# Kernel optimization log

Measured on AMD Instinct MI355X. Metric: run time of the kernel, lower is better.

## Reference

```python
"""Hybrid bidirectional encoder layer (parallel gated branches), applied to two request batches with shared weights.

Inputs:  x_prompt (BATCH, SEQ, D_MODEL), x_sample (DEC_BATCH, DEC_SEQ, D_MODEL), per-layer weights stacked on a leading DEPTH axis,
         one T5 relative-position bias table (T5_BUCKETS, H_B) shared by all layers.
Outputs: (y_prompt (BATCH, SEQ, D_MODEL), y_sample (DEC_BATCH, DEC_SEQ, D_MODEL)).

Per layer: h = RMSNorm(x); one combined input projection h @ w_in is partitioned into
  branch A: 2-D neighbourhood attention (q,k,v) + SiLU gate path z_a
  branch B: windowed grouped-query attention with sink logit + T5 bias (q,k,v) + SiLU gate path z_b
  merge gates g_a, g_b (per channel, D_MODEL wide)
Each branch output is multiplied by silu(z), projected to D_MODEL, the two are merged as
sigmoid(g_a)*A + sigmoid(g_b)*B, and one output projection w_out writes back to the residual stream.
"""
import math
import jax, jax.numpy as jnp
from jax import lax
import numpy as np

D_MODEL = 1024
BATCH = 8
SEQ = 4096
DEPTH = 1
DEC_BATCH = 8
DEC_SEQ = 8192

HEAD_DIM = 64
H_A = 8
H_B = 8
KVH_B = 2
G_B = H_B // KVH_B
W_A = H_A * HEAD_DIM
W_B = H_B * HEAD_DIM
W_KV_B = KVH_B * HEAD_DIM
GRID_W = 64
NA_ROWS = 8
NA_COLS = 16
WINDOW = 128
BLOCK = 128
T5_BUCKETS = 32
T5_MAX_DIST = 128
EPS = 1e-6
SPLITS = (W_A, W_A, W_A, W_A, W_B, W_KV_B, W_KV_B, W_B, D_MODEL, D_MODEL)
D_IN = sum(SPLITS)


def rmsnorm(x, g):
    xf = x.astype(jnp.float32)
    y = xf * lax.rsqrt(jnp.mean(xf * xf, axis=-1, keepdims=True) + EPS)
    return (y * g.astype(jnp.float32)).astype(x.dtype)


def t5_bucket(rel):
    """Bidirectional T5 bucket of relative position rel = key_pos - query_pos."""
    half = T5_BUCKETS // 2
    max_exact = half // 2
    n = jnp.abs(rel)
    large = max_exact + (jnp.log(jnp.maximum(n, 1).astype(jnp.float32) / max_exact)
                         / math.log(T5_MAX_DIST / max_exact) * (half - max_exact)).astype(jnp.int32)
    large = jnp.minimum(large, half - 1)
    return jnp.where(rel > 0, half, 0) + jnp.where(n < max_exact, n, large)


def neighbourhood_attention(q, k, v, rpb):
    """2-D neighbourhood attention on the (ROWS, GRID_W) token grid.
    q, k, v: (B, L, H_A, HEAD_DIM) (already QK-normed); rpb: (H_A, 2*NA_ROWS-1, 2*NA_COLS-1).
    Each query attends to the kr x NA_COLS clamped window of grid neighbours. Returns (B, L, W_A)."""
    B, L, H, dh = q.shape
    rows = L // GRID_W
    kr = min(NA_ROWS, rows)
    qg = q.reshape(B, rows, GRID_W, H, dh)
    kg = k.reshape(B, rows, GRID_W, H, dh)
    vg = v.reshape(B, rows, GRID_W, H, dh)
    col = np.arange(GRID_W)
    cs = np.clip(col - NA_COLS // 2, 0, GRID_W - NA_COLS)
    cidx = cs[:, None] + np.arange(NA_COLS)[None, :]
    dc_idx = (cidx - col[:, None]) + (NA_COLS - 1)
    scale = 1.0 / math.sqrt(dh)

    def row_step(args):
        r, q_r = args
        rs = jnp.clip(r - kr // 2, 0, rows - kr)
        k_rows = lax.dynamic_slice_in_dim(kg, rs, kr, axis=1)
        v_rows = lax.dynamic_slice_in_dim(vg, rs, kr, axis=1)
        k_n = k_rows[:, :, cidx]
        v_n = v_rows[:, :, cidx]
        dr_idx = rs + jnp.arange(kr) - r + (NA_ROWS - 1)
        bias = rpb[:, dr_idx[None, :, None], dc_idx[:, None, :]]
        s = jnp.einsum('bqhd,brqchd->bhqrc', q_r, k_n).astype(jnp.float32) * scale
        s = s + bias[None].astype(jnp.float32)
        p = jax.nn.softmax(s.reshape(B, H, GRID_W, kr * NA_COLS), axis=-1)
        p = p.reshape(B, H, GRID_W, kr, NA_COLS).astype(v.dtype)
        return jnp.einsum('bhqrc,brqchd->bqhd', p, v_n)

    q_rows = jnp.moveaxis(qg, 1, 0)
    out = lax.map(row_step, (jnp.arange(rows), q_rows))
    return jnp.moveaxis(out, 0, 1).reshape(B, L, H * dh)


def window_gqa_attention(q, k, v, t5_table, sink):
    """Bidirectional windowed GQA (|i-j| <= WINDOW) in banded blocks, T5 bias, per-head sink logit.
    q: (B, L, H_B, dh), k, v: (B, L, KVH_B, dh); t5_table: (T5_BUCKETS, H_B); sink: (H_B,). Returns (B, L, W_B)."""
    B, L, H, dh = q.shape
    nb = L // BLOCK
    pad = ((0, 0), (BLOCK, BLOCK), (0, 0), (0, 0))
    kp = jnp.pad(k, pad).reshape(B, nb + 2, BLOCK, KVH_B, dh)
    vp = jnp.pad(v, pad).reshape(B, nb + 2, BLOCK, KVH_B, dh)
    kb = jnp.concatenate([kp[:, :-2], kp[:, 1:-1], kp[:, 2:]], axis=2)
    vb = jnp.concatenate([vp[:, :-2], vp[:, 1:-1], vp[:, 2:]], axis=2)
    qb = q.reshape(B, nb, BLOCK, KVH_B, G_B, dh)
    scale = 1.0 / math.sqrt(dh)
    s = jnp.einsum('bnqkgd,bnskd->bnkgqs', qb, kb).astype(jnp.float32) * scale
    sidx = jnp.arange(3 * BLOCK)
    rel = sidx[None, :] - BLOCK - jnp.arange(BLOCK)[:, None]
    key_pos = jnp.arange(nb)[:, None] * BLOCK + sidx[None, :] - BLOCK
    mask = (jnp.abs(rel) <= WINDOW)[None] & ((key_pos >= 0) & (key_pos < L))[:, None, :]
    bias = jnp.transpose(t5_table[t5_bucket(rel)], (2, 0, 1)).reshape(KVH_B, G_B, BLOCK, 3 * BLOCK)
    s = s + bias[None, None].astype(jnp.float32)
    s = jnp.where(mask[None, :, None, None], s, jnp.float32(-1e30))
    sink_l = jnp.broadcast_to(sink.astype(jnp.float32).reshape(1, 1, KVH_B, G_B, 1, 1),
                              s.shape[:-1] + (1,))
    p = jax.nn.softmax(jnp.concatenate([s, sink_l], axis=-1), axis=-1)[..., :-1].astype(v.dtype)
    o = jnp.einsum('bnkgqs,bnskd->bnqkgd', p, vb)
    return o.reshape(B, L, H * dh)


def encoder_layer(x, norm_g, w_in, qn_a, kn_a, rpb_a, qn_b, kn_b, sink_b, w_o_a, w_o_b, w_out, t5_table):
    B, L, D = x.shape
    h = rmsnorm(x, norm_g)
    proj = h @ w_in
    qa, ka, va, za, qb, kb, vb, zb, ga, gb = jnp.split(proj, np.cumsum(SPLITS)[:-1], axis=-1)
    qa = rmsnorm(qa.reshape(B, L, H_A, HEAD_DIM), qn_a)
    ka = rmsnorm(ka.reshape(B, L, H_A, HEAD_DIM), kn_a)
    va = va.reshape(B, L, H_A, HEAD_DIM)
    oa = neighbourhood_attention(qa, ka, va, rpb_a) * jax.nn.silu(za)
    oa = oa @ w_o_a
    qb = rmsnorm(qb.reshape(B, L, H_B, HEAD_DIM), qn_b)
    kb = rmsnorm(kb.reshape(B, L, KVH_B, HEAD_DIM), kn_b)
    vb = vb.reshape(B, L, KVH_B, HEAD_DIM)
    ob = window_gqa_attention(qb, kb, vb, t5_table, sink_b) * jax.nn.silu(zb)
    ob = ob @ w_o_b
    merged = jax.nn.sigmoid(ga) * oa + jax.nn.sigmoid(gb) * ob
    return x + merged @ w_out


def setup_inputs(seed: int = 0) -> dict:
    key = jax.random.key(seed)
    ks = jax.random.split(key, 16)
    f32 = jnp.float32
    nrm = lambda k, shape, s: jax.random.normal(k, shape, f32) * s
    return {
        "x_prompt": nrm(ks[0], (BATCH, SEQ, D_MODEL), 1.0),
        "x_sample": nrm(ks[1], (DEC_BATCH, DEC_SEQ, D_MODEL), 1.0),
        "norm_g": 1.0 + nrm(ks[2], (DEPTH, D_MODEL), 0.02),
        "w_in": nrm(ks[3], (DEPTH, D_MODEL, D_IN), D_MODEL ** -0.5),
        "qn_a": 1.0 + nrm(ks[4], (DEPTH, HEAD_DIM), 0.02),
        "kn_a": 1.0 + nrm(ks[5], (DEPTH, HEAD_DIM), 0.02),
        "rpb_a": nrm(ks[6], (DEPTH, H_A, 2 * NA_ROWS - 1, 2 * NA_COLS - 1), 0.1),
        "qn_b": 1.0 + nrm(ks[7], (DEPTH, HEAD_DIM), 0.02),
        "kn_b": 1.0 + nrm(ks[8], (DEPTH, HEAD_DIM), 0.02),
        "sink_b": nrm(ks[9], (DEPTH, H_B), 0.5),
        "w_o_a": nrm(ks[10], (DEPTH, W_A, D_MODEL), W_A ** -0.5),
        "w_o_b": nrm(ks[11], (DEPTH, W_B, D_MODEL), W_B ** -0.5),
        "w_out": nrm(ks[12], (DEPTH, D_MODEL, D_MODEL), D_MODEL ** -0.5),
        "t5_table": nrm(ks[13], (T5_BUCKETS, H_B), 0.1),
    }


def reference(x_prompt, x_sample, norm_g, w_in, qn_a, kn_a, rpb_a, qn_b, kn_b, sink_b,
              w_o_a, w_o_b, w_out, t5_table):
    y_prompt = x_prompt
    y_sample = x_sample
    for l in range(DEPTH):
        params = (norm_g[l], w_in[l], qn_a[l], kn_a[l], rpb_a[l], qn_b[l], kn_b[l], sink_b[l],
                  w_o_a[l], w_o_b[l], w_out[l], t5_table)
        y_prompt = encoder_layer(y_prompt, *params)
        y_sample = encoder_layer(y_sample, *params)
    return (y_prompt, y_sample)
```

## Files before the change

kernel.hip:

```cpp
#include <hip/hip_runtime.h>
#include <cstdio>
#include <cstdint>
namespace pg8 {
#define PG8_LAS __attribute__((address_space(3)))
typedef unsigned short bf16_t;
typedef short bf16x8 __attribute__((ext_vector_type(8)));
typedef float f32x4 __attribute__((ext_vector_type(4)));
typedef unsigned u32x4 __attribute__((ext_vector_type(4)));
typedef int i32x4 __attribute__((ext_vector_type(4)));
constexpr int BM = 256, BK = 64, HALF = 128, HTB = HALF * BK * 2  , STAGE_BYTES = 8 * HTB, NXCD = 8, WGM = 8;

__host__ __device__ __forceinline__ int lds_byte(int r, int c) { const int st = (r >> 4) * 2 + (c >> 5), rr = r & 15, cc = c & 31, ob = rr * 64 + cc * 2; return st * 1024 + (ob ^ (((ob >> 9) & 1) << 5)); }
__host__ __device__ __forceinline__ void stage_rc(int b, int& R, int& C) { const int st = b / 1024, sb = b % 1024, swz = sb ^ (((sb >> 9) & 1) << 5); R = (st >> 1) * 16 + swz / 64; C = (st & 1) * 32 + (swz % 64) / 2; }
__host__ __device__ __forceinline__ int perm32(int rho) { const int n = rho >> 4, i = rho & 15; return 8 * (i >> 2) + 4 * n + (i & 3); }

struct Unit { int pm, pn, kh; };
struct Gemm { const bf16_t* A; const bf16_t* Bt; int lda, ldb, K; };

struct StaticOrder {
    int nM, nN, nwg, G, c, ks;
    __host__ __device__ void init(int M, int N, int G_, int c_, int ks_ = 1) { nM = M / BM; nN = N / BM; nwg = nM * nN; G = G_; c = c_; ks = ks_; }
    __host__ __device__ bool next(int i, Unit& u) const {
        const int it = (ks == 2) ? (i >> 1) : i; u.kh = (ks == 2) ? (i & 1) : 0;
        const long L = (long)it * G + c; if (L >= nwg) return false;
        int wgid = (int)L; { const int q = nwg / NXCD, r = nwg % NXCD, xcd = wgid % NXCD, off = wgid / NXCD; wgid = (xcd < r ? xcd * (q + 1) : r * (q + 1) + (xcd - r) * q) + off; }
        const int nig = WGM * nN, gid = wgid / nig, fm = gid * WGM, gsz = (nM - fm) < WGM ? (nM - fm) : WGM;
        u.pm = fm + ((wgid % nig) % gsz); u.pn = (wgid % nig) / gsz; return true;
    }
    __device__ __forceinline__ void a_ready(const Unit&) const {}
    __device__ __forceinline__ void done(const Unit&) const {}
};

__device__ __forceinline__ unsigned cvt_pk_bf16(float lo, float hi) { unsigned r; asm volatile("v_cvt_pk_bf16_f32 %0, %1, %2" : "=v"(r) : "v"(lo), "v"(hi)); return r; }
__device__ __forceinline__ float bf_lo(unsigned w) { return __uint_as_float(w << 16); }
__device__ __forceinline__ float bf_hi(unsigned w) { return __uint_as_float(w & 0xffff0000u); }
__device__ __forceinline__ float sigmoidf_(float v) { return __builtin_amdgcn_rcpf(1.0f + __builtin_amdgcn_exp2f(-1.4426950408889634f * v)); }

constexpr float C2 = 0.125f * 1.4426950408889634f;
constexpr float LOG2E = 1.4426950408889634f;

__device__ __forceinline__ void swap8(u32x4& a, u32x4& b, bool up) {
    const u32x4 send = up ? a : b; u32x4 recv;
#pragma unroll
    for (int k = 0; k < 4; ++k) recv[k] = (unsigned)__builtin_amdgcn_mov_dpp((int)send[k], 0x128, 0xf, 0xf, false);
    const u32x4 first = up ? recv : a, second = up ? b : recv; a = first; b = second;
}
__device__ __forceinline__ void swap8f(f32x4& a, f32x4& b, bool up) { u32x4 x = __builtin_bit_cast(u32x4, a), y = __builtin_bit_cast(u32x4, b); swap8(x, y, up); a = __builtin_bit_cast(f32x4, x); b = __builtin_bit_cast(f32x4, y); }

__device__ __forceinline__ void proj_rows(f32x4 (&v)[2][2], bool norm, float sc, const f32x4 (&wv)[2][2], bf16_t* rowp, size_t ld, bool up) {
    if (norm) {
        float ss = 0.f;
#pragma unroll
        for (int bj = 0; bj < 2; ++bj)
#pragma unroll
            for (int n = 0; n < 2; ++n) { const f32x4 x = v[bj][n]; ss += (x[0] * x[0] + x[1] * x[1]) + (x[2] * x[2] + x[3] * x[3]); }
        ss += __shfl_xor(ss, 16); ss += __shfl_xor(ss, 32);
        const float rs = __builtin_amdgcn_rsqf(ss * (1.0f / 64.0f) + 1e-6f) * sc;
#pragma unroll
        for (int bj = 0; bj < 2; ++bj)
#pragma unroll
            for (int n = 0; n < 2; ++n) v[bj][n] = v[bj][n] * rs * wv[bj][n];
    }
    u32x4 o0, o1;
    o0.x = cvt_pk_bf16(v[0][0][0], v[0][0][1]); o0.y = cvt_pk_bf16(v[0][0][2], v[0][0][3]); o0.z = cvt_pk_bf16(v[0][1][0], v[0][1][1]); o0.w = cvt_pk_bf16(v[0][1][2], v[0][1][3]);
    o1.x = cvt_pk_bf16(v[1][0][0], v[1][0][1]); o1.y = cvt_pk_bf16(v[1][0][2], v[1][0][3]); o1.z = cvt_pk_bf16(v[1][1][0], v[1][1][1]); o1.w = cvt_pk_bf16(v[1][1][2], v[1][1][3]);
    swap8(o0, o1, up);
    __builtin_nontemporal_store(o0, (u32x4*)rowp); __builtin_nontemporal_store(o1, (u32x4*)(rowp + (size_t)8 * ld));
}
struct EpiProjI8 {
    static constexpr bool PERM = true, AFTER_DRAIN = false;
    bf16_t *QA, *KA, *VA, *ZA, *QB, *KVB, *ZB; unsigned char* G8; const PG8_LAS float* wL; const float* rowscale; const PG8_LAS float* csL; PG8_LAS float* rsL;
    struct Pre {};
    __device__ __forceinline__ void preload(Pre&, const Unit& u, int wr, int wc, int fr, int fq) const {
        if (wr == 0 && wc == 0) __builtin_amdgcn_global_load_lds((const unsigned*)(rowscale + u.pm * BM + (fq * 16 + fr) * 4), (PG8_LAS unsigned*)rsL, 16, 0, 0);
    }
    __device__ __forceinline__ static float sum_fq(float x) {
        { auto rr = __builtin_amdgcn_permlane16_swap(__float_as_uint(x), __float_as_uint(x), false, false); x = __uint_as_float(rr[0]) + __uint_as_float(rr[1]); }
        { auto rr = __builtin_amdgcn_permlane32_swap(__float_as_uint(x), __float_as_uint(x), false, false); x = __uint_as_float(rr[0]) + __uint_as_float(rr[1]); }
        return x;
    }
    __device__ __forceinline__ void operator()(const f32x4 (&acc)[2][2][4][2], const Unit& u, int wr, int wc, int fr, int fq, const Pre&) const {
        const int pn = u.pn;
        const bool up = (fr & 8) != 0;
        float rs[8];
#pragma unroll
        for (int g = 0; g < 8; ++g) rs[g] = rsL[(g >> 2) * HALF + wr * 64 + (g & 3) * 16 + fr];
        f32x4 csv[2][2];
#pragma unroll
        for (int bj = 0; bj < 2; ++bj)
#pragma unroll
            for (int n = 0; n < 2; ++n) csv[bj][n] = *(const PG8_LAS f32x4*)(csL + pn * BM + wc * 64 + 32 * bj + 8 * fq + 4 * n);
        if (pn >= 13) {
            unsigned char* gp = G8 + (size_t)(u.pm * 8 + (pn - 13)) * 65536 + (size_t)(((wr * 4 + wc) * 64) + fq * 16 + fr) * 16;
#pragma unroll
            for (int bj = 0; bj < 2; ++bj)
#pragma unroll
                for (int n = 0; n < 2; ++n) csv[bj][n] = csv[bj][n] * -LOG2E;
#pragma unroll
            for (int g = 0; g < 8; ++g) {
                const float rsc = rs[g];
                u32x4 o;
#pragma unroll
                for (int bj = 0; bj < 2; ++bj)
#pragma unroll
                    for (int n = 0; n < 2; ++n) {
                        f32x4 x = __builtin_convertvector(__builtin_bit_cast(i32x4, acc[g >> 2][bj][g & 3][n]), f32x4) * (csv[bj][n] * rsc);
#pragma unroll
                        for (int i = 0; i < 4; ++i) x[i] = __builtin_amdgcn_exp2f(x[i]);
                        x = x + 1.0f;
#pragma unroll
                        for (int i = 0; i < 4; ++i) x[i] = __builtin_amdgcn_rcpf(x[i]);
                        x = x * 255.0f + 0.5f;
                        o[bj * 2 + n] = (unsigned)x[0] | ((unsigned)x[1] << 8) | ((unsigned)x[2] << 16) | ((unsigned)x[3] << 24); }
                __builtin_nontemporal_store(o, (u32x4*)(gp + g * 8192));
            }
            return;
        }
        bf16_t* base; int ld = 512, coff; int w = 64; bool norm = false; float sc = 1.0f;
        if (pn < 2)        { base = QA;  coff = pn * 256;        norm = true; w = 0; sc = C2; }
        else if (pn < 4)   { base = KA;  coff = (pn - 2) * 256;  norm = true; w = 64; }
        else if (pn < 6)   { base = VA;  coff = (pn - 4) * 256; }
        else if (pn < 8)   { base = ZA;  coff = (pn - 6) * 256; }
        else if (pn < 10)  { base = QB;  coff = (pn - 8) * 256;  norm = true; w = 128; sc = C2; }
        else if (pn == 10) { base = KVB; ld = 256; coff = 0;     norm = wc < 2; w = 192; }
        else               { base = ZB;  coff = (pn - 11) * 256; }
        const int col0 = coff + wc * 64 + 8 * fq + (up ? 32 : 0);
        const size_t ldz = (size_t)ld;
        bf16_t* const p0 = base + (size_t)(u.pm * BM + wr * 64 + (fr & 7)) * ldz + col0;
        f32x4 wv[2][2];
#pragma unroll
        for (int bj = 0; bj < 2; ++bj)
#pragma unroll
            for (int n = 0; n < 2; ++n) wv[bj][n] = *(const PG8_LAS f32x4*)(wL + w + 32 * bj + 8 * fq + 4 * n) * sc;
#pragma unroll
        for (int g = 0; g < 8; ++g) {
            const float r = rs[g];
            f32x4 v[2][2];
            if (norm) {
#pragma unroll
                for (int bj = 0; bj < 2; ++bj)
#pragma unroll
                    for (int n = 0; n < 2; ++n) v[bj][n] = __builtin_convertvector(__builtin_bit_cast(i32x4, acc[g >> 2][bj][g & 3][n]), f32x4) * csv[bj][n];
                f32x4 s4 = v[0][0] * v[0][0];
                s4 = __builtin_elementwise_fma(v[0][1], v[0][1], s4); s4 = __builtin_elementwise_fma(v[1][0], v[1][0], s4); s4 = __builtin_elementwise_fma(v[1][1], v[1][1], s4);
                const float ss = sum_fq((s4[0] + s4[1]) + (s4[2] + s4[3]));
                const float f = r * __builtin_amdgcn_rsqf((r * r) * ss * (1.0f / 64.0f) + 1e-6f);
#pragma unroll
                for (int bj = 0; bj < 2; ++bj)
#pragma unroll
                    for (int n = 0; n < 2; ++n) v[bj][n] = v[bj][n] * (wv[bj][n] * f);
            } else {
#pragma unroll
                for (int bj = 0; bj < 2; ++bj)
#pragma unroll
                    for (int n = 0; n < 2; ++n) v[bj][n] = __builtin_convertvector(__builtin_bit_cast(i32x4, acc[g >> 2][bj][g & 3][n]), f32x4) * (csv[bj][n] * r);
            }
            u32x4 o0, o1;
            o0.x = cvt_pk_bf16(v[0][0][0], v[0][0][1]); o0.y = cvt_pk_bf16(v[0][0][2], v[0][0][3]); o0.z = cvt_pk_bf16(v[0][1][0], v[0][1][1]); o0.w = cvt_pk_bf16(v[0][1][2], v[0][1][3]);
            o1.x = cvt_pk_bf16(v[1][0][0], v[1][0][1]); o1.y = cvt_pk_bf16(v[1][0][2], v[1][0][3]); o1.z = cvt_pk_bf16(v[1][1][0], v[1][1][1]); o1.w = cvt_pk_bf16(v[1][1][2], v[1][1][3]);
            swap8(o0, o1, up);
            bf16_t* rowp = p0 + (size_t)((g >> 2) * HALF + (g & 3) * 16) * ldz;
            __builtin_nontemporal_store(o0, (u32x4*)rowp); __builtin_nontemporal_store(o1, (u32x4*)(rowp + 8 * ldz));
        }
    }
};

struct EpiMerge {
    static constexpr bool PERM = true, AFTER_DRAIN = false;
    bf16_t* U; const unsigned char* G8;
    struct Pre {}; __device__ __forceinline__ void preload(Pre&, const Unit&, int, int, int, int) const {}
    __device__ __forceinline__ static f32x4 ub4(unsigned w) { return (f32x4){(float)(w & 255u), (float)((w >> 8) & 255u), (float)((w >> 16) & 255u), (float)(w >> 24)}; }
    __device__ __forceinline__ void mid(f32x4 (&acc)[2][2][4][2], const Unit& u, int wr, int wc, int fr, int fq) const {
        const unsigned char* ga = G8 + (size_t)(u.pm * 8 + u.pn) * 65536 + (size_t)(((wr * 4 + wc) * 64) + fq * 16 + fr) * 16;
        const unsigned char* gb = ga + 4 * 65536;
        u32x4 qa = *(const u32x4*)ga, qb = *(const u32x4*)gb;
#pragma unroll
        for (int c = 0; c < 8; ++c) {
            const u32x4 ca = qa, cb = qb;
            if (c + 1 < 8) { qa = *(const u32x4*)(ga + (c + 1) * 8192); qb = *(const u32x4*)(gb + (c + 1) * 8192); }
#pragma unroll
            for (int bj = 0; bj < 2; ++bj)
#pragma unroll
                for (int n = 0; n < 2; ++n) { const f32x4 a = ub4(ca[bj * 2 + n]); f32x4 b = ub4(cb[bj * 2 + n]);
#pragma unroll
                    for (int i = 0; i < 4; ++i) b[i] = __builtin_amdgcn_rcpf(fmaxf(b[i], 1.0f));
                    acc[c >> 2][bj][c & 3][n] = acc[c >> 2][bj][c & 3][n] * (a * b); }
        }
    }
    __device__ __forceinline__ void operator()(f32x4 (&acc)[2][2][4][2], const Unit& u, int wr, int wc, int fr, int fq, const Pre&) const {
        if (u.kh == 0) { mid(acc, u, wr, wc, fr, fq); return; }
        const unsigned char* gb = G8 + (size_t)(u.pm * 8 + 4 + u.pn) * 65536 + (size_t)(((wr * 4 + wc) * 64) + fq * 16 + fr) * 16;
        const bool up = (fr & 8) != 0;
        const int col0 = u.pn * BM + wc * 64 + 8 * fq + (up ? 32 : 0);
        const size_t rowb = (size_t)(u.pm * BM + wr * 64 + (fr & 7));
        u32x4 qb[8];
#pragma unroll
        for (int c = 0; c < 8; ++c) qb[c] = *(const u32x4*)(gb + c * 8192);
#pragma unroll
        for (int ai = 0; ai < 2; ++ai)
#pragma unroll
            for (int m = 0; m < 4; ++m) {
                f32x4 v[2][2];
#pragma unroll
                for (int bj = 0; bj < 2; ++bj)
#pragma unroll
                    for (int n = 0; n < 2; ++n) v[bj][n] = acc[ai][bj][m][n] * (__builtin_elementwise_max(ub4(qb[ai * 4 + m][bj * 2 + n]), (f32x4){1.f, 1.f, 1.f, 1.f}) * (1.0f / 255.0f));
                u32x4 o0, o1;
                o0.x = cvt_pk_bf16(v[0][0][0], v[0][0][1]); o0.y = cvt_pk_bf16(v[0][0][2], v[0][0][3]); o0.z = cvt_pk_bf16(v[0][1][0], v[0][1][1]); o0.w = cvt_pk_bf16(v[0][1][2], v[0][1][3]);
                o1.x = cvt_pk_bf16(v[1][0][0], v[1][0][1]); o1.y = cvt_pk_bf16(v[1][0][2], v[1][0][3]); o1.z = cvt_pk_bf16(v[1][1][0], v[1][1][1]); o1.w = cvt_pk_bf16(v[1][1][2], v[1][1][3]);
                swap8(o0, o1, up);
                bf16_t* rowp = U + (rowb + ai * HALF + m * 16) * 1024 + col0;
                *(u32x4*)rowp = o0; *(u32x4*)(rowp + (size_t)8 * 1024) = o1;
            }
    }
};

struct EpiOut {
    static constexpr bool PERM = true, AFTER_DRAIN = false;
    const float* xp; const float* xs; float* out; int MP;
    struct Pre {}; __device__ __forceinline__ void preload(Pre&, const Unit&, int, int, int, int) const {}
    __device__ __forceinline__ void operator()(const f32x4 (&acc)[2][2][4][2], const Unit& u, int wr, int wc, int fr, int fq, const Pre&) const {
        const bool up = (fr & 8) != 0;
        const int col0 = u.pn * BM + wc * 64 + 8 * fq + (up ? 4 : 0); const int r0 = u.pm * BM;
        const float* __restrict__ xb = ((r0 < MP) ? xp + (size_t)r0 * 1024 : xs + (size_t)(r0 - MP) * 1024) + (size_t)(wr * 64 + (fr & 7)) * 1024 + col0;
        float* __restrict__ ob = out + (size_t)r0 * 1024 + (size_t)(wr * 64 + (fr & 7)) * 1024 + col0;
        f32x4 xv[8][2][2];
#define EO_LOAD(g) do { _Pragma("unroll") for (int bj = 0; bj < 2; ++bj) _Pragma("unroll") for (int h = 0; h < 2; ++h) \
            xv[g][bj][h] = *(const f32x4*)(xb + (size_t)(((g) >> 2) * HALF + ((g) & 3) * 16 + 8 * h) * 1024 + 32 * bj); } while (0)
        EO_LOAD(0); EO_LOAD(1); EO_LOAD(2);
#pragma unroll
        for (int g = 0; g < 8; ++g) {
            if (g + 3 < 8) EO_LOAD(g + 3);
#pragma unroll
            for (int bj = 0; bj < 2; ++bj) { f32x4 a = acc[g >> 2][bj][g & 3][0], b = acc[g >> 2][bj][g & 3][1]; swap8f(a, b, up);
                *(f32x4*)(ob + (size_t)((g >> 2) * HALF + (g & 3) * 16) * 1024 + 32 * bj) = xv[g][bj][0] + a;
                *(f32x4*)(ob + (size_t)((g >> 2) * HALF + (g & 3) * 16 + 8) * 1024 + 32 * bj) = xv[g][bj][1] + b; }
        }
#undef EO_LOAD
    }
};

template <class Epi, class Sched, bool ALIGN_EPI = false, bool SP2 = false, bool I8 = false>
__device__ __forceinline__ void gemm_phase(PG8_LAS unsigned char* lds, const Gemm g, const Sched& S, const Epi& E) {
    const int tid = threadIdx.x, wid = __builtin_amdgcn_readfirstlane(tid >> 6), lane = tid & 63, wr = wid >> 2, wc = wid & 3, fr = lane & 15, fq = lane >> 4;
    const int K = g.K, nt = K / BK;
    unsigned voffA[2], voffB[2];
#pragma unroll
    for (int i = 0; i < 2; ++i) { int R, C; stage_rc(tid * 16 + i * 8192, R, C); const int Rb = Epi::PERM ? ((R & ~31) + perm32(R & 31)) : R;
        voffA[i] = (unsigned)(R * g.lda + C) * 2u; voffB[i] = (unsigned)(Rb * g.ldb + C) * 2u; }
    const size_t kstep = (size_t)(BK * 2);
    const size_t hstepA = (size_t)HALF * g.lda * 2, hstepB = (size_t)HALF * g.ldb * 2;
    const size_t tstepA = 2 * hstepA, tstepB = 2 * hstepB;
    const unsigned ldsw = (unsigned)wid * 1024u;
    const int aoff = lds_byte(wr * 64 + fr, fq * 8), boff = lds_byte(wc * 32 + fr, fq * 8);
#define PG8_SA(b, h) (((b) * 2 + (h)) * HTB)
#define PG8_SB(b, h) ((4 + (b) * 2 + (h)) * HTB)
#define PG8_STAGE(bufoff, gbase, voff) do { _Pragma("unroll") for (int _i = 0; _i < 2; ++_i) \
        __builtin_amdgcn_global_load_lds((const unsigned*)((const char*)(gbase) + (voff)[_i]), (PG8_LAS unsigned*)(lds + (bufoff) + ldsw + _i * 8192), 16, 0, 0); } while (0)
#define PG8_LDA(dst, b, h) do { _Pragma("unroll") for (int m = 0; m < 4; ++m) _Pragma("unroll") for (int k = 0; k < 2; ++k) dst[m][k] = *(const PG8_LAS bf16x8*)(lds + PG8_SA(b, h) + aoff + m * 2048 + k * 1024); } while (0)
#define PG8_LDB(dst, b, h) do { _Pragma("unroll") for (int n = 0; n < 2; ++n) _Pragma("unroll") for (int k = 0; k < 2; ++k) dst[n][k] = *(const PG8_LAS bf16x8*)(lds + PG8_SB(b, h) + boff + n * 2048 + k * 1024); } while (0)
#define PG8_MMA(ai, bj, At, Bt) do { __builtin_amdgcn_s_setprio(1); _Pragma("unroll") for (int m = 0; m < 4; ++m) _Pragma("unroll") for (int n = 0; n < 2; ++n) _Pragma("unroll") for (int k = 0; k < 2; ++k) \
        { if constexpr (I8) acc[ai][bj][m][n] = __builtin_bit_cast(f32x4, __builtin_amdgcn_mfma_i32_16x16x64_i8(__builtin_bit_cast(i32x4, Bt[n][k]), __builtin_bit_cast(i32x4, At[m][k]), __builtin_bit_cast(i32x4, acc[ai][bj][m][n]), 0, 0, 0)); \
          else acc[ai][bj][m][n] = __builtin_amdgcn_mfma_f32_16x16x32_bf16(Bt[n][k], At[m][k], acc[ai][bj][m][n], 0, 0, 0); } __builtin_amdgcn_s_setprio(0); } while (0)
#define PG8_WAIT_V(n) asm volatile("s_waitcnt vmcnt(" #n ")" ::: "memory")
#define PG8_WAIT_L(n) asm volatile("s_waitcnt lgkmcnt(" #n ")" ::: "memory")
#define PG8_BAR __builtin_amdgcn_s_barrier()
#define PG8_SCHED __builtin_amdgcn_sched_barrier(0)
    Unit cur, nxt; int ui = 0;
    if (!S.next(0, cur)) return;
    typename Epi::Pre pre;
    f32x4 acc[2][2][4][2];
#pragma unroll
    for (int a = 0; a < 2; ++a)
#pragma unroll
        for (int b = 0; b < 2; ++b)
#pragma unroll
            for (int m = 0; m < 4; ++m)
#pragma unroll
                for (int n = 0; n < 2; ++n) acc[a][b][m][n] = (f32x4){0.f, 0.f, 0.f, 0.f};
    bf16x8 At[4][2], B0[2][2], B1[2][2];
    const size_t khstep = (size_t)K * 2;
    const char* cA = (const char*)g.A + (size_t)cur.pm * tstepA + cur.kh * khstep; const char* cB = (const char*)g.Bt + (size_t)cur.pn * tstepB + cur.kh * khstep;
    S.a_ready(cur);
    if constexpr (SP2) {
        PG8_STAGE(PG8_SB(0, 0), cB, voffB); PG8_STAGE(PG8_SB(0, 1), cB + hstepB, voffB); PG8_STAGE(PG8_SA(0, 0), cA, voffA); PG8_STAGE(PG8_SA(0, 1), cA + hstepA, voffA);
        if (wr == 1) PG8_BAR;
        PG8_WAIT_V(2); PG8_BAR;
        PG8_STAGE(PG8_SB(1, 0), cB + kstep, voffB); PG8_STAGE(PG8_SA(1, 0), cA + kstep, voffA); PG8_STAGE(PG8_SB(1, 1), cB + hstepB + kstep, voffB);
        PG8_WAIT_V(6); PG8_BAR;
    } else {
        PG8_STAGE(PG8_SB(0, 0), cB, voffB); PG8_STAGE(PG8_SA(0, 0), cA, voffA); PG8_STAGE(PG8_SB(0, 1), cB + hstepB, voffB); PG8_STAGE(PG8_SA(0, 1), cA + hstepA, voffA);
        if (wr == 1) PG8_BAR;
        PG8_WAIT_V(4); PG8_BAR;
        PG8_STAGE(PG8_SB(1, 0), cB + kstep, voffB); PG8_STAGE(PG8_SA(1, 0), cA + kstep, voffA); PG8_STAGE(PG8_SB(1, 1), cB + hstepB + kstep, voffB);
        PG8_WAIT_V(6); PG8_BAR;
    }
    for (;;) {
        const bool has_next = S.next(ui + 1, nxt);
        const char* nA = has_next ? (const char*)g.A + (size_t)nxt.pm * tstepA + nxt.kh * khstep : cA; const char* nB = has_next ? (const char*)g.Bt + (size_t)nxt.pn * tstepB + nxt.kh * khstep : cB;
        for (int t = 0; t < nt; t += 2) {
            const bool last = (t == nt - 2);
            const char* a1 = cA + (size_t)(t + 1) * kstep;
            const char* a2 = last ? nA : cA + (size_t)(t + 2) * kstep; const char* b2 = last ? nB : cB + (size_t)(t + 2) * kstep;
            const char* a3 = a2 + kstep; const char* b3 = b2 + kstep;
            if (last && has_next) S.a_ready(nxt);
            if (last) E.preload(pre, cur, wr, wc, fr, fq);
            if constexpr (SP2) {
            PG8_LDB(B0, 0, 0); PG8_LDB(B1, 0, 1); PG8_SCHED; PG8_LDA(At, 0, 0); PG8_STAGE(PG8_SA(1, 1), a1 + hstepA, voffA);
            PG8_WAIT_V(8); PG8_WAIT_L(0); PG8_BAR; PG8_MMA(0, 0, At, B0); PG8_MMA(0, 1, At, B1); PG8_BAR; PG8_SCHED;
            PG8_LDA(At, 0, 1); PG8_STAGE(PG8_SB(0, 0), b2, voffB); PG8_STAGE(PG8_SB(0, 1), b2 + hstepB, voffB); PG8_STAGE(PG8_SA(0, 0), a2, voffA);
            PG8_WAIT_V(8); PG8_WAIT_L(0); PG8_BAR; PG8_MMA(1, 0, At, B0); PG8_MMA(1, 1, At, B1); PG8_BAR; PG8_SCHED;
            PG8_LDB(B0, 1, 0); PG8_LDB(B1, 1, 1); PG8_SCHED; PG8_LDA(At, 1, 0); PG8_STAGE(PG8_SA(0, 1), a2 + hstepA, voffA);
            PG8_WAIT_V(8); PG8_WAIT_L(0); PG8_BAR; PG8_MMA(0, 0, At, B0); PG8_MMA(0, 1, At, B1); PG8_BAR; PG8_SCHED;
            PG8_LDA(At, 1, 1); PG8_STAGE(PG8_SB(1, 0), b3, voffB); PG8_STAGE(PG8_SB(1, 1), b3 + hstepB, voffB); PG8_STAGE(PG8_SA(1, 0), a3, voffA);
            PG8_WAIT_V(8); PG8_WAIT_L(0); PG8_BAR; PG8_MMA(1, 0, At, B0); PG8_MMA(1, 1, At, B1); PG8_BAR; PG8_SCHED;
            } else {
            PG8_LDB(B0, 0, 0); PG8_SCHED; PG8_LDA(At, 0, 0); PG8_STAGE(PG8_SA(1, 1), a1 + hstepA, voffA);
            PG8_WAIT_L(8); PG8_BAR; PG8_WAIT_L(0); PG8_MMA(0, 0, At, B0); PG8_BAR; PG8_SCHED;
            PG8_LDB(B1, 0, 1); PG8_STAGE(PG8_SB(0, 0), b2, voffB);
            PG8_BAR; PG8_WAIT_L(0); PG8_MMA(0, 1, At, B1); PG8_BAR;
            PG8_LDA(At, 0, 1); PG8_STAGE(PG8_SA(0, 0), a2, voffA);
            PG8_BAR; PG8_WAIT_L(0); PG8_MMA(1, 0, At, B0); PG8_BAR; PG8_SCHED;
            PG8_STAGE(PG8_SB(0, 1), b2 + hstepB, voffB);
            PG8_WAIT_V(6); PG8_BAR; PG8_MMA(1, 1, At, B1); PG8_BAR;
            PG8_LDB(B0, 1, 0); PG8_SCHED; PG8_LDA(At, 1, 0); PG8_STAGE(PG8_SA(0, 1), a2 + hstepA, voffA);
            PG8_WAIT_L(8); PG8_BAR; PG8_WAIT_L(0); PG8_MMA(0, 0, At, B0); PG8_BAR; PG8_SCHED;
            PG8_LDB(B1, 1, 1); PG8_STAGE(PG8_SB(1, 0), b3, voffB);
            PG8_BAR; PG8_WAIT_L(0); PG8_MMA(0, 1, At, B1); PG8_BAR;
            PG8_LDA(At, 1, 1); PG8_STAGE(PG8_SA(1, 0), a3, voffA);
            PG8_BAR; PG8_WAIT_L(0); PG8_MMA(1, 0, At, B0); PG8_BAR; PG8_SCHED;
            PG8_STAGE(PG8_SB(1, 1), b3 + hstepB, voffB);
            PG8_WAIT_V(6); PG8_BAR; PG8_MMA(1, 1, At, B1); PG8_BAR;
            }
        }
        if constexpr (ALIGN_EPI) { if (wr == 0) PG8_BAR; }
        if constexpr (!Epi::AFTER_DRAIN) { E(acc, cur, wr, wc, fr, fq, pre); S.done(cur); }
        if (!has_next) break;
        if (nxt.kh == 0) {
#pragma unroll
        for (int a = 0; a < 2; ++a)
#pragma unroll
            for (int b = 0; b < 2; ++b)
#pragma unroll
                for (int m = 0; m < 4; ++m)
#pragma unroll
                    for (int n = 0; n < 2; ++n) acc[a][b][m][n] = (f32x4){0.f, 0.f, 0.f, 0.f};
        }
        cur = nxt; cA = nA; cB = nB; ++ui;
        if constexpr (ALIGN_EPI) { if (wr == 1) PG8_BAR; }
    }
    PG8_WAIT_V(0);
    if constexpr (!ALIGN_EPI) { if (wr == 0) PG8_BAR; }
    PG8_BAR;
    if constexpr (Epi::AFTER_DRAIN) { E.fused(acc, cur, wr, wc, fr, fq, lds, wid, lane); S.done(cur); }
#undef PG8_SA
#undef PG8_SB
#undef PG8_STAGE
#undef PG8_LDA
#undef PG8_LDB
#undef PG8_MMA
#undef PG8_WAIT_V
#undef PG8_WAIT_L
#undef PG8_BAR
#undef PG8_SCHED
}
}

constexpr int NWAVES = 8;
constexpr int DM = 1024, DIN = 5376, SEQ_P = 4096, SEQ_S = 8192, NB = 8;
constexpr int MP = NB * SEQ_P, MS = NB * SEQ_S, M = MP + MS;
constexpr size_t MiB = 1u << 20;
constexpr size_t WS_CTL = 0, CTL_ZERO_BYTES = 1 * MiB;
constexpr size_t WS_WIN = 2 * MiB, WS_WO = 13 * MiB, WS_WOUT = 15 * MiB;
constexpr size_t WS_XN = 32 * MiB;
constexpr size_t WS_QA = 224 * MiB, WS_KA = 320 * MiB, WS_VA = 416 * MiB, WS_ZA = 512 * MiB, WS_QB = 608 * MiB, WS_ZB = 704 * MiB, WS_KVB = 800 * MiB;
constexpr size_t WS_MRG = WS_QA;
constexpr size_t WS_XN8 = 848 * MiB, WS_RSC = 944 * MiB, WS_WG8 = 946 * MiB;
constexpr size_t WS_END = 952 * MiB;
constexpr int NBF = 0, NI8 = 5376;
constexpr int CW_CMAX = 8192;
constexpr int CW_BAR = 4096;
constexpr int RING_OFF = 0, RING_BYTES = 131072, LDS_BYTES = 163840, LDSCTL_OFF = LDS_BYTES - 1024, MISC_OFF = LDSCTL_OFF + 320, ATT_LDS_BYTES = LDSCTL_OFF;

#define GAS __attribute__((address_space(1)))
#define LAS __attribute__((address_space(3)))
typedef unsigned short bf16;
typedef unsigned v4u __attribute__((ext_vector_type(4)));
typedef float f32x4 __attribute__((ext_vector_type(4)));
typedef GAS unsigned gu32;
#define LDS_WAIT() asm volatile("s_waitcnt lgkmcnt(0)" ::: "memory")
#define VM_WAIT() asm volatile("s_waitcnt vmcnt(0)" ::: "memory")
__device__ __forceinline__ unsigned f2bf(float f) { unsigned u = __builtin_bit_cast(unsigned, f); return (u + 0x7fffu + ((u >> 16) & 1u)) >> 16; }
__device__ __forceinline__ unsigned pk2(float lo, float hi) { return f2bf(lo) | (f2bf(hi) << 16); }
__device__ __forceinline__ float bf2f(unsigned short b) { return __uint_as_float((unsigned)b << 16); }

#define XB_TMO      128
#define XB_XCNT(j)  (256  + 64 * (j))
#define XB_XSUB(j)  (1280 + 64 * (j))
#define XB_XGEN(j)  (2304 + 64 * (j))
#define XB_TOP      3328
#define XB_TOPGEN   3392
#define XCD_BAR_WORDS 3456
#define XB_SPIN_CAP (1u << 18)

__device__ __forceinline__ unsigned xb_ld(unsigned* p)              { return __hip_atomic_load(p, __ATOMIC_RELAXED, __HIP_MEMORY_SCOPE_AGENT); }
__device__ __forceinline__ unsigned xb_add(unsigned* p, unsigned v) { return __hip_atomic_fetch_add(p, v, __ATOMIC_RELAXED, __HIP_MEMORY_SCOPE_AGENT); }
__device__ __forceinline__ unsigned xb_xcc_id() { return (unsigned)__builtin_amdgcn_s_getreg((3 << 11) | 20) & 0xFu; }
#define XB_SPIN(cond, bar) do { unsigned _sp = 0; while (cond) { __builtin_amdgcn_s_sleep(1); \
    if ((++_sp & 255u) == 0u) { if (xb_ld(&(bar)[XB_TMO])) break; if (_sp > XB_SPIN_CAP) { atomicAdd(&(bar)[XB_TMO], 1u); break; } } } } while (0)

struct XcdBarrier {
    unsigned* bar; unsigned x;
    volatile LAS unsigned* st;
};

__device__ __forceinline__ XcdBarrier xcd_barrier_post(unsigned* bar, volatile LAS unsigned* st) {
    XcdBarrier b; b.bar = bar; b.x = xb_xcc_id(); b.st = st;
    if (threadIdx.x == 0) (void)xb_add(&bar[XB_XCNT(b.x)], 1u);
    return b;
}
__device__ __forceinline__ void xcd_barrier_complete(unsigned* bar, unsigned x, unsigned& nloc, unsigned& nx) {
    const unsigned G = gridDim.x * gridDim.y * gridDim.z;
    unsigned sum, cnt, mine, sp = 0u;
    for (;;) {
        sum = 0u; cnt = 0u; mine = 0u;
#pragma unroll
        for (unsigned j = 0; j < 16; ++j) { const unsigned c = xb_ld(&bar[XB_XCNT(j)]); sum += c; cnt += (c > 0u) ? 1u : 0u; mine = (j == x) ? c : mine; }
        if (sum == G) break;
        __builtin_amdgcn_s_sleep(1);
        if ((++sp & 255u) == 0u) { if (xb_ld(&bar[XB_TMO])) break; if (sp > XB_SPIN_CAP) { atomicAdd(&bar[XB_TMO], 1u); break; } }
    }
    nloc = mine > 0u ? mine : 1u; nx = cnt > 0u ? cnt : 1u;
}

__device__ __forceinline__ void xcd_barrier(const XcdBarrier& b) {
    asm volatile("s_waitcnt vmcnt(0)" ::: "memory");
    __syncthreads();
    if (threadIdx.x == 0) {
        unsigned* bar = b.bar;
        __builtin_amdgcn_s_waitcnt(0);
        unsigned nloc = b.st[0], nx = b.st[1];
        if (nloc == 0u) { xcd_barrier_complete(bar, b.x, nloc, nx); b.st[0] = nloc; b.st[1] = nx; }
        const unsigned old = xb_add(&bar[XB_XSUB(b.x)], 1u);
        const unsigned gen = old / nloc;
        if (old + 1u == (gen + 1u) * nloc) {
            __builtin_amdgcn_fence(__ATOMIC_RELEASE, "agent");
            asm volatile("s_waitcnt vmcnt(0)" ::: "memory");
            const unsigned og = xb_add(&bar[XB_TOP], 1u);
            const unsigned tg = og / nx;
            if (og + 1u == (tg + 1u) * nx) xb_add(&bar[XB_TOPGEN], 1u);
            else XB_SPIN(xb_ld(&bar[XB_TOPGEN]) == tg, bar);
            __builtin_amdgcn_fence(__ATOMIC_ACQUIRE, "agent");
            xb_add(&bar[XB_XGEN(b.x)], 1u);
            asm volatile("s_waitcnt vmcnt(0)" ::: "memory");
        } else {
            XB_SPIN(xb_ld(&bar[XB_XGEN(b.x)]) == gen, bar);
            __builtin_amdgcn_fence(__ATOMIC_ACQUIRE, "agent");
            asm volatile("s_waitcnt vmcnt(0)" ::: "memory");
        }
    }
    __syncthreads();
}


struct Frame {
    LAS unsigned char* lds; volatile LAS unsigned* MISC; gu32* ctl;
    int tid, lane, wave, vcu, G;
    const float *xp, *xs, *norm_g, *w_in, *qn_a, *kn_a, *rpb, *qn_b, *kn_b, *sink, *w_o_a, *w_o_b, *w_out, *t5; float* out;
    bf16 *Win_t, *Wo_t, *Wout_t, *XN, *QA, *KA, *VA, *ZA, *QB, *ZB, *KVB, *MRG; unsigned char *XN8, *WG8; float *RSC, *CS;
};
__device__ __forceinline__ float wave_sum(float v) {
#pragma unroll
    for (int o = 1; o < 64; o <<= 1) v += __shfl_xor(v, o);
    return v;
}
__device__ __forceinline__ float wave_max(float v) {
#pragma unroll
    for (int o = 1; o < 64; o <<= 1) v = fmaxf(v, __shfl_xor(v, o));
    return v;
}
__host__ __device__ __forceinline__ int colperm(int cs) { return (cs & ~255) | (((cs >> 5) & 1) << 7) | (((cs >> 6) & 3) << 5) | (cs & 31); }
__device__ __forceinline__ int src_col_bf(int nb) { const int t = nb >> 3; return (t < 2 ? 256 * t : 2048 + 256 * (t - 2)) + 32 * (nb & 7); }
__device__ __forceinline__ int src_col_i8(int nb) { return 32 * nb; }
template <int MAP> __device__ __forceinline__ int src_col(int c0, int nb) { return MAP == 0 ? c0 + 32 * nb : (MAP == 1 ? src_col_bf(nb) : src_col_i8(nb)); }
template <int MAP>
__device__ __forceinline__ void p0_transpose_item(const float* W, int ldw, int c0, int ncb, bf16* WT, int ldk, int koff, LAS float* scr, int item, int lane) {
    const int kb = item / ncb, nb = item % ncb, k0 = 64 * kb, n0 = 32 * nb; c0 = src_col<MAP>(c0, nb) - n0;
#pragma unroll 8
    for (int i = 0; i < 32; ++i) { const int kk = 2 * i + (lane >> 5); scr[kk * 33 + (lane & 31)] = W[(size_t)(k0 + kk) * ldw + c0 + n0 + (lane & 31)]; }
    LDS_WAIT(); asm volatile("" ::: "memory");
    const int c = lane & 7;
#pragma unroll
    for (int j = 0; j < 4; ++j) { const int n = (lane >> 3) + 8 * j; const LAS float* s = scr + (8 * c) * 33 + n;
        v4u o; o.x = pk2(s[0 * 33], s[1 * 33]); o.y = pk2(s[2 * 33], s[3 * 33]); o.z = pk2(s[4 * 33], s[5 * 33]); o.w = pk2(s[6 * 33], s[7 * 33]);
        *(GAS v4u*)(WT + (size_t)colperm(n0 + n) * ldk + koff + k0 + 8 * c) = o; }
    LDS_WAIT(); asm volatile("" ::: "memory");
}
__device__ __forceinline__ void p0_quant_block(const float* W, int ldw, int nb, unsigned char* W8, float* cs, LAS float* scr, LAS float* red, int wave, int lane) {
    const int n0 = 32 * nb, kw = 128 * wave;
    float mx = 0.f;
#pragma unroll 8
    for (int i = 0; i < 64; ++i) { const int kk = kw + 2 * i + (lane >> 5); mx = fmaxf(mx, fabsf(W[(size_t)kk * ldw + n0 + (lane & 31)])); }
    mx = fmaxf(mx, __shfl_xor(mx, 32));
    if (lane < 32) red[wave * 32 + lane] = mx;
    __syncthreads();
    const int c = lane & 7;
    float cmx[4];
#pragma unroll
    for (int j = 0; j < 4; ++j) { const int n = (lane >> 3) + 8 * j; float m = 0.f;
#pragma unroll
        for (int w = 0; w < NWAVES; ++w) m = fmaxf(m, red[w * 32 + n]);
        cmx[j] = fmaxf(m, 1e-30f); if (wave == 0 && c == 0) cs[n0 + n] = cmx[j] * (1.0f / 127.0f); }
#pragma unroll
    for (int hk = 0; hk < 2; ++hk) {
        const int k0 = kw + 64 * hk;
#pragma unroll 8
        for (int i = 0; i < 32; ++i) { const int kk = 2 * i + (lane >> 5); scr[kk * 33 + (lane & 31)] = W[(size_t)(k0 + kk) * ldw + n0 + (lane & 31)]; }
        LDS_WAIT(); asm volatile("" ::: "memory");
#pragma unroll
        for (int j = 0; j < 4; ++j) { const int n = (lane >> 3) + 8 * j; const LAS float* s = scr + (8 * c) * 33 + n; const float qs = 127.0f / cmx[j];
            unsigned lo = 0u, hi = 0u;
#pragma unroll
            for (int e = 0; e < 4; ++e) { lo |= ((unsigned)(int)rintf(s[e * 33] * qs) & 255u) << (8 * e); hi |= ((unsigned)(int)rintf(s[(4 + e) * 33] * qs) & 255u) << (8 * e); }
            *(GAS unsigned long long*)(W8 + (size_t)colperm(n0 + n) * 1024 + k0 + 8 * c) = (unsigned long long)lo | ((unsigned long long)hi << 32); }
        LDS_WAIT(); asm volatile("" ::: "memory");
    }
    __syncthreads();
}
#define WRED_STEP(OP, x, ctrl) x = OP(x, __int_as_float(__builtin_amdgcn_update_dpp(0, __float_as_int(x), ctrl, 0xf, 0xf, false)))
#define WRED_SWAP(OP, x, which) do { auto rr_ = __builtin_amdgcn_permlane##which##_swap(__float_as_uint(x), __float_as_uint(x), false, false); x = OP(__uint_as_float(rr_[0]), __uint_as_float(rr_[1])); } while (0)
__device__ __forceinline__ float wr_add(float a, float b) { return a + b; }
__device__ __forceinline__ float wr_max(float a, float b) { return fmaxf(a, b); }
__device__ __forceinline__ float wave_sum_dpp(float x) { WRED_STEP(wr_add, x, 0xB1); WRED_STEP(wr_add, x, 0x4E); WRED_STEP(wr_add, x, 0x124); WRED_STEP(wr_add, x, 0x128); WRED_SWAP(wr_add, x, 16); WRED_SWAP(wr_add, x, 32); return x; }
__device__ __forceinline__ float wave_max_dpp(float x) { WRED_STEP(wr_max, x, 0xB1); WRED_STEP(wr_max, x, 0x4E); WRED_STEP(wr_max, x, 0x124); WRED_STEP(wr_max, x, 0x128); WRED_SWAP(wr_max, x, 16); WRED_SWAP(wr_max, x, 32); return x; }
template <int NR>
__device__ __forceinline__ void rms_rows(const float* const (&xrow)[NR], const float* g, bf16* const (&orow)[NR], unsigned char* const (&o8row)[NR], float* const (&rsc)[NR], int lane) {
    f32x4 v[NR][4];
#pragma unroll
    for (int r = 0; r < NR; ++r) { const GAS f32x4* xr = (const GAS f32x4*)xrow[r] + lane;
#pragma unroll
        for (int j = 0; j < 4; ++j) v[r][j] = __builtin_nontemporal_load(xr + 64 * j); }
    const GAS f32x4* gr = (const GAS f32x4*)g + lane;
    f32x4 gv[4];
#pragma unroll
    for (int j = 0; j < 4; ++j) gv[j] = gr[64 * j];
    float ss[NR], am[NR];
#pragma unroll
    for (int r = 0; r < NR; ++r) { f32x4 s4 = v[r][0] * v[r][0];
#pragma unroll
        for (int j = 1; j < 4; ++j) s4 = __builtin_elementwise_fma(v[r][j], v[r][j], s4);
        ss[r] = (s4[0] + s4[1]) + (s4[2] + s4[3]); }
#pragma unroll
    for (int r = 0; r < NR; ++r) ss[r] = wave_sum_dpp(ss[r]);
#pragma unroll
    for (int r = 0; r < NR; ++r) { const float rs = __builtin_amdgcn_rsqf(ss[r] * (1.f / DM) + 1e-6f);
        f32x4 m4 = {0.f, 0.f, 0.f, 0.f};
#pragma unroll
        for (int j = 0; j < 4; ++j) { v[r][j] = v[r][j] * (gv[j] * rs); m4 = __builtin_elementwise_max(m4, __builtin_elementwise_abs(v[r][j])); }
        am[r] = fmaxf(fmaxf(m4[0], m4[1]), fmaxf(m4[2], m4[3])); }
#pragma unroll
    for (int r = 0; r < NR; ++r) am[r] = fmaxf(wave_max_dpp(am[r]), 1e-30f);
#pragma unroll
    for (int r = 0; r < NR; ++r) { const float qs = 127.0f * __builtin_amdgcn_rcpf(am[r]);
        GAS unsigned* q4 = (GAS unsigned*)o8row[r] + lane;
#pragma unroll
        for (int j = 0; j < 4; ++j) { const f32x4 t = __builtin_elementwise_fma(v[r][j], (f32x4){qs, qs, qs, qs}, (f32x4){12582912.f, 12582912.f, 12582912.f, 12582912.f});
            const unsigned lo = __builtin_amdgcn_perm(__float_as_uint(t[1]), __float_as_uint(t[0]), 0x0c0c0400u), hi = __builtin_amdgcn_perm(__float_as_uint(t[3]), __float_as_uint(t[2]), 0x0c0c0400u);
            q4[64 * j] = __builtin_amdgcn_perm(hi, lo, 0x05040100u); }
        if (lane == 0) *rsc[r] = am[r] * (1.0f / 127.0f); }
}
__device__ __forceinline__ void p0_prologue(Frame& F) {
    LAS float* scr = (LAS float*)(F.lds + RING_OFF + F.wave * 16384);
    const int gw = F.vcu * NWAVES + F.wave, NGW = F.G * NWAVES;
    constexpr int I_OA = (512 / 64) * (DM / 32), I_OUT = (DM / 64) * (DM / 32);
    constexpr int NITEMS = 2 * I_OA + I_OUT;
    { LAS float* red = (LAS float*)(F.lds + RING_OFF + NWAVES * 16384);
      for (int nb = F.vcu; nb < NI8 / 32; nb += F.G) p0_quant_block(F.w_in, DIN, nb, F.WG8, F.CS, scr, red, F.wave, F.lane); }
    for (int it = gw; it < NITEMS; it += NGW) {
        int r = it;
        if (r < I_OA) { p0_transpose_item<0>(F.w_o_a, DM, 0, DM / 32, F.Wo_t, DM, 0, scr, r, F.lane); continue; } r -= I_OA;
        if (r < I_OA) { p0_transpose_item<0>(F.w_o_b, DM, 0, DM / 32, F.Wo_t, DM, 512, scr, r, F.lane); continue; } r -= I_OA;
        p0_transpose_item<0>(F.w_out, DM, 0, DM / 32, F.Wout_t, DM, 0, scr, r, F.lane);
    }
    static_assert(M % 4 == 0 && MP % 4 == 0, "row quads");
    for (int m4 = gw; m4 < M / 4; m4 += NGW) {
        const float* xr[4]; bf16* orow[4]; unsigned char* o8[4]; float* rsc[4];
#pragma unroll
        for (int r = 0; r < 4; ++r) { const int m = 4 * m4 + r; xr[r] = (m < MP) ? F.xp + (size_t)m * DM : F.xs + (size_t)(m - MP) * DM; orow[r] = F.XN + (size_t)m * DM;
            o8[r] = F.XN8 + (size_t)m * DM; rsc[r] = F.RSC + m; }
        rms_rows<4>(xr, F.norm_g, orow, o8, rsc, F.lane);
    }
}
__device__ __forceinline__ int t5_bucket(int rel) {
    const int n = rel < 0 ? -rel : rel; int b;
    if (n < 8) b = n; else { const int lg = 31 - __clz(n * n); b = 8 + (lg - 6); b = b > 15 ? 15 : b; }
    return b + (rel > 0 ? 16 : 0);
}
__device__ __forceinline__ float dot8(v4u q, v4u k) {
    return (pg8::bf_lo(q.x) * pg8::bf_lo(k.x) + pg8::bf_hi(q.x) * pg8::bf_hi(k.x)) + (pg8::bf_lo(q.y) * pg8::bf_lo(k.y) + pg8::bf_hi(q.y) * pg8::bf_hi(k.y))
         + (pg8::bf_lo(q.z) * pg8::bf_lo(k.z) + pg8::bf_hi(q.z) * pg8::bf_hi(k.z)) + (pg8::bf_lo(q.w) * pg8::bf_lo(k.w) + pg8::bf_hi(q.w) * pg8::bf_hi(k.w));
}
__device__ __forceinline__ void attn_naive_A(Frame& F) {
    const int gw = F.vcu * NWAVES + F.wave, NGW = F.G * NWAVES, lane = F.lane;
    for (int idx = gw; idx < M * 8; idx += NGW) {
        const int m = idx >> 3, h = idx & 7;
        int base, t, rows;
        if (m < MP) { base = m & ~(SEQ_P - 1); t = m & (SEQ_P - 1); rows = SEQ_P / 64; } else { const int mm = m - MP; base = MP + (mm & ~(SEQ_S - 1)); t = mm & (SEQ_S - 1); rows = SEQ_S / 64; }
        const int r = t >> 6, c = t & 63;
        int rs = r - 4; rs = rs < 0 ? 0 : rs; rs = rs > rows - 8 ? rows - 8 : rs;
        int cs = c - 8; cs = cs < 0 ? 0 : cs; cs = cs > 48 ? 48 : cs;
        const GAS v4u* qp = (const GAS v4u*)(F.QA + (size_t)m * 512 + h * 64);
        v4u qv[8];
#pragma unroll
        for (int i = 0; i < 8; ++i) qv[i] = qp[i];
        float s0, s1;
#pragma unroll
        for (int jj = 0; jj < 2; ++jj) {
            const int j = lane + 64 * jj, kr = rs + (j >> 4), kc = cs + (j & 15), tok = base + kr * 64 + kc;
            const GAS v4u* kp = (const GAS v4u*)(F.KA + (size_t)tok * 512 + h * 64);
            float d = 0.f;
#pragma unroll
            for (int i = 0; i < 8; ++i) d += dot8(qv[i], kp[i]);
            d += F.rpb[(h * 15 + (kr - r + 7)) * 31 + (kc - c + 15)] * pg8::LOG2E;
            if (jj == 0) s0 = d; else s1 = d;
        }
        const float mx = wave_max(fmaxf(s0, s1));
        const float p0 = __builtin_amdgcn_exp2f(s0 - mx), p1 = __builtin_amdgcn_exp2f(s1 - mx);
        const float l = wave_sum(p0 + p1);
        float o = 0.f;
        for (int j = 0; j < 128; ++j) {
            const float pj = __shfl(j < 64 ? p0 : p1, j & 63);
            const int kr = rs + (j >> 4), kc = cs + (j & 15), tok = base + kr * 64 + kc;
            o += pj * bf2f(F.VA[(size_t)tok * 512 + h * 64 + lane]);
        }
        const float z = bf2f(F.ZA[(size_t)m * 512 + h * 64 + lane]);
        F.XN[(size_t)m * 1024 + h * 64 + lane] = (bf16)f2bf(o / l * z);
    }
}
__device__ __forceinline__ void attn_naive_B(Frame& F) {
    const int gw = F.vcu * NWAVES + F.wave, NGW = F.G * NWAVES, lane = F.lane;
    for (int idx = gw; idx < M * 8; idx += NGW) {
        const int m = idx >> 3, h = idx & 7, kvh = h >> 2;
        int base, t, L;
        if (m < MP) { base = m & ~(SEQ_P - 1); t = m & (SEQ_P - 1); L = SEQ_P; } else { const int mm = m - MP; base = MP + (mm & ~(SEQ_S - 1)); t = mm & (SEQ_S - 1); L = SEQ_S; }
        const GAS v4u* qp = (const GAS v4u*)(F.QB + (size_t)m * 512 + h * 64);
        v4u qv[8];
#pragma unroll
        for (int i = 0; i < 8; ++i) qv[i] = qp[i];
        float s[5]; float mxl = -INFINITY;
#pragma unroll
        for (int jj = 0; jj < 5; ++jj) {
            const int rel = -128 + lane + 64 * jj, j = t + rel; const bool valid = rel <= 128 && j >= 0 && j < L;
            float d = -INFINITY;
            if (valid) {
                const GAS v4u* kp = (const GAS v4u*)(F.KVB + (size_t)(base + j) * 256 + kvh * 64);
                d = 0.f;
#pragma unroll
                for (int i = 0; i < 8; ++i) d += dot8(qv[i], kp[i]);
                d += F.t5[t5_bucket(rel) * 8 + h] * pg8::LOG2E;
            }
            s[jj] = d; mxl = fmaxf(mxl, d);
        }
        const float sl = F.sink[h] * pg8::LOG2E;
        const float mx = fmaxf(wave_max(mxl), sl);
        float ps = 0.f;
#pragma unroll
        for (int jj = 0; jj < 5; ++jj) { s[jj] = __builtin_amdgcn_exp2f(s[jj] - mx); ps += s[jj]; }
        const float l = wave_sum(ps) + __builtin_amdgcn_exp2f(sl - mx);
        float o = 0.f;
#pragma unroll
        for (int jj = 0; jj < 5; ++jj) {
            for (int jl = 0; jl < 64; ++jl) {
                const int rel = -128 + jl + 64 * jj, j = t + rel;
                if (rel > 128 || j < 0 || j >= L) continue;
                const float pj = __shfl(s[jj], jl);
                o += pj * bf2f(F.KVB[(size_t)(base + j) * 256 + 128 + kvh * 64 + lane]);
            }
        }
        const float z = bf2f(F.ZB[(size_t)m * 512 + h * 64 + lane]);
        F.XN[(size_t)m * 1024 + 512 + h * 64 + lane] = (bf16)f2bf(o / l * z);
    }
}

namespace att {
typedef short bf16x8 __attribute__((ext_vector_type(8)));
typedef short s16x4 __attribute__((ext_vector_type(4)));
typedef float f32x16 __attribute__((ext_vector_type(16)));
typedef float f32x2_t __attribute__((ext_vector_type(2)));
typedef __bf16 bf16x2_t __attribute__((ext_vector_type(2)));
constexpr int KB_BYTES = 8192, DHS = 4160, VB_BYTES = 2 * DHS, BUF_BYTES = KB_BYTES + VB_BYTES;
#ifndef ATT_DPF
#define ATT_DPF 2
#endif
constexpr int DPF = ATT_DPF, NS = 4;
constexpr int L_KV = 0, L_RPB = 66560, L_T5 = L_RPB + 4096, L_ZO = L_T5 + 12288, L_Q = L_ZO + 32768, L_WSF = L_Q + 32768, L_RED = L_WSF + 2048, L_END = L_RED + 512;
static_assert(NS * BUF_BYTES <= L_RPB && L_END <= ATT_LDS_BYTES, "attention LDS map");
__device__ __forceinline__ constexpr int crow(int r, int hi) { return (r & 3) + 8 * (r >> 2) + 4 * hi; }
__device__ __forceinline__ unsigned cvtpk(float lo, float hi) { f32x2_t v = {lo, hi}; bf16x2_t b = __builtin_convertvector(v, bf16x2_t); return __builtin_bit_cast(unsigned, b); }
__device__ __forceinline__ s16x4 vtr(const LAS char* p) { return __builtin_bit_cast(s16x4, __builtin_amdgcn_ds_read_tr16_b64_v4i16((LAS s16x4*)p)); }
__device__ __forceinline__ int clampi(int v, int lo, int hi) { return v < lo ? lo : (v > hi ? hi : v); }

template <bool MASKED>
__device__ __forceinline__ void subtile(const LAS char* kp, const int (&koff)[4], const LAS char* vp, const LAS float* tab, const f32x16& colmask, const bf16x8 (&qr)[4], f32x16 (&o)[2], float& lsum) {
    bf16x8 kf[4];
#pragma unroll
    for (int d0 = 0; d0 < 4; ++d0) kf[d0] = *(const LAS bf16x8*)(kp + koff[d0]);
    f32x16 s;
#pragma unroll
    for (int r = 0; r < 16; ++r) s[r] = tab[crow(r, 0)];
    s16x4 vl[2][2], vh[2][2];
#pragma unroll
    for (int dh = 0; dh < 2; ++dh)
#pragma unroll
        for (int ks = 0; ks < 2; ++ks) { vl[dh][ks] = vtr(vp + dh * DHS + ks * 1024); vh[dh][ks] = vtr(vp + dh * DHS + ks * 1024 + 512); }
    if (MASKED) {
#pragma unroll
        for (int r = 0; r < 16; ++r) s[r] += colmask[r]; }
#pragma unroll
    for (int d0 = 0; d0 < 4; ++d0) s = __builtin_amdgcn_mfma_f32_32x32x16_bf16(kf[d0], qr[d0], s, 0, 0, 0);
    float a0 = 0.f, a1 = 0.f;
#pragma unroll
    for (int r = 0; r < 16; r += 2) { s[r] = __builtin_amdgcn_exp2f(s[r]); s[r + 1] = __builtin_amdgcn_exp2f(s[r + 1]); a0 += s[r]; a1 += s[r + 1]; }
    lsum += a0 + a1;
    v4u pw0, pw1;
    pw0.x = cvtpk(s[0], s[1]); pw0.y = cvtpk(s[2], s[3]); pw0.z = cvtpk(s[4], s[5]); pw0.w = cvtpk(s[6], s[7]);
    pw1.x = cvtpk(s[8], s[9]); pw1.y = cvtpk(s[10], s[11]); pw1.z = cvtpk(s[12], s[13]); pw1.w = cvtpk(s[14], s[15]);
#pragma unroll
    for (int dh = 0; dh < 2; ++dh) {
        const bf16x8 v0 = (bf16x8){vl[dh][0][0], vl[dh][0][1], vl[dh][0][2], vl[dh][0][3], vh[dh][0][0], vh[dh][0][1], vh[dh][0][2], vh[dh][0][3]};
        const bf16x8 v1 = (bf16x8){vl[dh][1][0], vl[dh][1][1], vl[dh][1][2], vl[dh][1][3], vh[dh][1][0], vh[dh][1][1], vh[dh][1][2], vh[dh][1][3]};
        o[dh] = __builtin_amdgcn_mfma_f32_32x32x16_bf16(__builtin_bit_cast(bf16x8, pw0), v0, o[dh], 0, 0, 0);
        o[dh] = __builtin_amdgcn_mfma_f32_32x32x16_bf16(__builtin_bit_cast(bf16x8, pw1), v1, o[dh], 0, 0, 0);
    }
}

__device__ __forceinline__ void wave_epilogue(LAS char* L, int wave, int lane, f32x16 (&o)[2], float l, bf16* OG, int tok0, int tok1, int ocol) {
    const int r32 = lane & 31, hi = lane >> 5;
    LAS float* wsf = (LAS float*)(L + L_WSF) + wave * 64;
    LAS bf16* stg = (LAS bf16*)(L + L_ZO) + wave * 2048;
    if (hi == 0) wsf[r32] = __builtin_amdgcn_rcpf(l);
    LDS_WAIT();
#pragma unroll
    for (int r = 0; r < 16; ++r) { const int orow = crow(r, 0) + 4 * hi; const float rl = wsf[orow];
#pragma unroll
        for (int dh = 0; dh < 2; ++dh) { const int idx = orow * 64 + dh * 32 + r32; const float z = bf2f(stg[idx]); stg[idx] = (bf16)f2bf(o[dh][r] * rl * z * pg8::sigmoidf_(z)); } }
    LDS_WAIT();
#pragma unroll
    for (int i = 0; i < 4; ++i) { const int row = i * 8 + (lane >> 3), ch = lane & 7; const int tok = (row < 16 ? tok0 : tok1 - 16) + row;
        const v4u v = *(const LAS v4u*)(stg + row * 64 + ch * 8);
        *(GAS v4u*)(OG + (size_t)tok * 1024 + ocol + ch * 8) = v; }
    LDS_WAIT();
}

__device__ __forceinline__ void setup(Frame& F, LAS char* L) {
    const int tid = F.tid; LAS float* red = (LAS float*)(L + L_RED);
    float mx[6] = {0.f, 0.f, 0.f, 0.f, 0.f, 0.f};
    if (tid < 64) { mx[0] = fabsf(F.qn_a[tid]); mx[1] = fabsf(F.kn_a[tid]); mx[2] = fabsf(F.qn_b[tid]); mx[3] = fabsf(F.kn_b[tid]); }
    for (int i = tid; i < 8 * 15 * 31; i += NWAVES * 64) mx[4] = fmaxf(mx[4], fabsf(F.rpb[i]));
    if (tid < 256) mx[5] = fabsf(F.t5[tid]);
    if (tid < 8) mx[5] = fmaxf(mx[5], fabsf(F.sink[tid]));
#pragma unroll
    for (int k = 0; k < 6; ++k) { const float v = wave_max(mx[k]); if (F.lane == 0) red[F.wave * 6 + k] = v; }
    __syncthreads();
#pragma unroll
    for (int k = 0; k < 6; ++k) { float v = 0.f;
#pragma unroll
        for (int w = 0; w < NWAVES; ++w) v = fmaxf(v, red[w * 6 + k]); mx[k] = v; }
    const float M0a = pg8::C2 * 64.f * mx[0] * mx[1] + pg8::LOG2E * mx[4], M0b = pg8::C2 * 64.f * mx[2] * mx[3] + pg8::LOG2E * mx[5];
    LAS float* t5L = (LAS float*)(L + L_T5);
    for (int i = tid; i < 8 * 384; i += NWAVES * 64) { const int h = i / 384, rel = (i % 384) - 192; const int n = rel < 0 ? -rel : rel;
        t5L[i] = (n <= 128) ? F.t5[t5_bucket(rel) * 8 + h] * pg8::LOG2E - M0b : -INFINITY; }
    __syncthreads();
    if (tid == 0) { red[48] = M0b; red[49] = M0a; }
    __syncthreads();
}

__device__ __forceinline__ void glds16(const void* gsrc, unsigned lds_dst) { unsigned keep;
    asm volatile("s_mov_b32 %0, m0\n\ts_mov_b32 m0, %2\n\ts_nop 0\n\tglobal_load_lds_dwordx4 %1, off\n\ts_mov_b32 m0, %0" : "=&s"(keep) : "v"(gsrc), "s"(lds_dst) : "memory"); }
#define ATT_WAIT_BAR(N) asm volatile("s_waitcnt vmcnt(" #N ") lgkmcnt(0)\n\ts_barrier" ::: "memory")
#define ATT_WB_CASE(N) case N: ATT_WAIT_BAR(N); break;
__device__ __forceinline__ void wait_bar(int n) {
    switch (n < 0 ? 0 : (n > 20 ? 20 : n)) { ATT_WB_CASE(0) ATT_WB_CASE(1) ATT_WB_CASE(2) ATT_WB_CASE(3) ATT_WB_CASE(4) ATT_WB_CASE(5) ATT_WB_CASE(6) ATT_WB_CASE(7) ATT_WB_CASE(8) ATT_WB_CASE(9) ATT_WB_CASE(10)
        ATT_WB_CASE(11) ATT_WB_CASE(12) ATT_WB_CASE(13) ATT_WB_CASE(14) ATT_WB_CASE(15) ATT_WB_CASE(16) ATT_WB_CASE(17) ATT_WB_CASE(18) ATT_WB_CASE(19) default: ATT_WAIT_BAR(20); break; } }
#define ATT_WV_CASE(N) case N: asm volatile("s_waitcnt vmcnt(" #N ")" ::: "memory"); break;
__device__ __forceinline__ void wait_vm(int n) {
    switch (n < 0 ? 0 : (n > 20 ? 20 : n)) { ATT_WV_CASE(0) ATT_WV_CASE(1) ATT_WV_CASE(2) ATT_WV_CASE(3) ATT_WV_CASE(4) ATT_WV_CASE(5) ATT_WV_CASE(6) ATT_WV_CASE(7) ATT_WV_CASE(8) ATT_WV_CASE(9) ATT_WV_CASE(10)
        ATT_WV_CASE(11) ATT_WV_CASE(12) ATT_WV_CASE(13) ATT_WV_CASE(14) ATT_WV_CASE(15) ATT_WV_CASE(16) ATT_WV_CASE(17) ATT_WV_CASE(18) ATT_WV_CASE(19) default: asm volatile("s_waitcnt vmcnt(20)" ::: "memory"); break; } }
struct VmBook {
    int since_pair, since_z, since_q;
    __device__ __forceinline__ void init() { since_pair = since_z = since_q = 1 << 20; }
    __device__ __forceinline__ void issued(int n) { since_pair += n; since_z += n; since_q += n; }
};
__device__ __forceinline__ void dma_rows32(const bf16* p_lane, size_t pitch8, unsigned dst) {
#pragma unroll
    for (int i = 0; i < 4; ++i) glds16(p_lane + i * pitch8, (unsigned)__builtin_amdgcn_readfirstlane(dst + i * 1024));
}

__device__ __forceinline__ void decodeA(int ui, int& h, int& rows, int& base, int& r0) {
    int seq, rg;
    if (ui < 1024) { seq = ui >> 7; h = (ui >> 4) & 7; rg = ui & 15; rows = SEQ_P / 64; base = seq * SEQ_P; }
    else { const int u2 = ui - 1024; seq = u2 >> 8; h = (u2 >> 5) & 7; rg = u2 & 31; rows = SEQ_S / 64; base = MP + seq * SEQ_S; }
    r0 = 4 * rg;
}
__device__ __forceinline__ void build_rpb(Frame& F, LAS char* L, int h) {
    LAS float* rpbL = (LAS float*)(L + L_RPB); const float M0a = ((const LAS float*)(L + L_RED))[49];
    for (int i = F.tid; i < 16 * 64; i += NWAVES * 64) { const int row = i >> 6, col = i & 63;
        float v = 0.f; if (row == 15) v = -INFINITY; else if (col >= 16 && col <= 46) v = F.rpb[(h * 15 + row) * 31 + (col - 16)] * pg8::LOG2E - M0a;
        rpbL[i] = v; }
}
__device__ __forceinline__ int rotA(int a, int T) { const int r0 = ((a + 11) / 12) * 12; return (r0 < a + T) ? r0 - a : 0; }
__device__ __forceinline__ int rowA(int a, int T, int k0, int p) { return (p < T - k0) ? a + k0 + p : a + p - (T - k0); }
struct CursorA {
    int u, t, T, k0; const bf16* pk; const bf16* pv;
    __device__ __forceinline__ void load_unit(const Frame& F, int klo, int vlo) {
        int h, rows, base, r0; decodeA(u, h, rows, base, r0);
        const int rs_lo = clampi(r0 - 4, 0, rows - 8), rs_hi = clampi(r0 - 1, 0, rows - 8) + 8; T = rs_hi - rs_lo; t = 0; k0 = rotA(rs_lo, T);
        const size_t tok = (size_t)(base + rs_lo * 64);
        pk = F.KA + tok * 512 + h * 64 + klo; pv = F.VA + tok * 512 + h * 64 + vlo;
    }
};
#define ATT_DMA(cur, slot) do { const unsigned so_ = (unsigned)(slot) * BUF_BYTES; glds16((cur).pk, (unsigned)__builtin_amdgcn_readfirstlane(kdst + so_)); glds16((cur).pv, (unsigned)__builtin_amdgcn_readfirstlane(vdst + so_)); } while (0)
#define ATT_QFRAGS() do { _Pragma("unroll") for (int d0 = 0; d0 < 4; ++d0) qr[d0] = *(const LAS bf16x8*)(L + L_Q + w * 4096 + r32 * 128 + (2 * d0 + hi) * 16); } while (0)

template <bool DO_COMPUTE = true, bool DO_EPI = true>
__device__ __forceinline__ void phase_A(Frame& F, LAS char* L) {
    const int lane = F.lane, w = F.wave, r32 = lane & 31, hi = lane >> 5;
    const int rp = w >> 2, cb = w & 3, c0 = 16 * cb, cw = (cb == 0) ? 0 : (cb == 1) ? 8 : (cb == 2) ? 24 : 32;
    const int c = c0 + (r32 & 15);
    const int lo = clampi(c - 8, 0, 48) - cw;
    f32x16 colmask;
#pragma unroll
    for (int r = 0; r < 16; ++r) colmask[r] = ((unsigned)(crow(r, 0) + 4 * hi - lo) < 16u) ? 0.f : -INFINITY;
    int koff[4];
    { const int row = cw + r32;
#pragma unroll
      for (int d0 = 0; d0 < 4; ++d0) koff[d0] = row * 128 + (((2 * d0 + hi) ^ ((row >> 1) & 7)) << 4); }
    const int voff = KB_BYTES + (cw + 4 * hi + ((lane & 15) >> 2)) * 64 + ((lane >> 4) & 1) * 32 + (lane & 3) * 8;
    const int krow = 8 * w + (lane >> 3), klo = krow * 512 + (((lane & 7) ^ ((krow >> 1) & 7)) << 3);
    const int vlo = (16 * (w & 3) + (lane >> 2)) * 512 + (w >> 2) * 32 + (lane & 3) * 8;
    const unsigned lds0 = (unsigned)(uintptr_t)L;
    const unsigned kdst = lds0 + L_KV + w * 1024, vdst = lds0 + L_KV + KB_BYTES + (w >> 2) * DHS + (w & 3) * 1024;
    const unsigned qdst = lds0 + L_Q + w * 4096, zdst = lds0 + L_ZO + w * 4096;
    const int qz_lane = (lane >> 3) * 512 + (lane & 7) * 8;
    const LAS float* rpbL = (const LAS float*)(L + L_RPB);
    const int NU = 3072;
    CursorA cur; cur.u = F.vcu; cur.load_unit(F, klo, vlo);
    int cur_h; { int rows_, base_, r0_; decodeA(F.vcu, cur_h, rows_, base_, r0_); }
    build_rpb(F, L, cur_h);
#define ATT_A_PIECE(P, uu, dst, i) do { int h_, rows_, base_, r0_; decodeA((uu), h_, rows_, base_, r0_); \
        glds16((P) + (size_t)(base_ + (r0_ + 2 * rp) * 64 + c0 + ((i) >> 1) * 64 + ((i) & 1) * 8) * 512 + h_ * 64 + qz_lane, (unsigned)__builtin_amdgcn_readfirstlane((dst) + (i) * 1024)); } while (0)
    VmBook vb; vb.init();
#pragma unroll
    for (int i = 0; i < 4; ++i) ATT_A_PIECE(F.QA, F.vcu, qdst, i);
    vb.issued(4); vb.since_q = 0;
    bool more = true; int wslot = 0, rslot = 0;
#define ATT_ISSUE_TILE() do { { const size_t ro_ = (size_t)(rowA(0, cur.T, cur.k0, cur.t)) * (64 * 512); const unsigned so_ = (unsigned)wslot * BUF_BYTES; \
            glds16(cur.pk + ro_, (unsigned)__builtin_amdgcn_readfirstlane(kdst + so_)); glds16(cur.pv + ro_, (unsigned)__builtin_amdgcn_readfirstlane(vdst + so_)); } \
        wslot = (wslot + 1) & (NS - 1); vb.issued(2); vb.since_pair = 0; \
        if (cur.t + 1 < cur.T) { ++cur.t; } else if (cur.u + F.G < NU) { cur.u += F.G; cur.load_unit(F, klo, vlo); } else { more = false; } } while (0)
    { const int np0 = (cur.T - cur.t >= 2) ? 2 : 1; ATT_ISSUE_TILE(); if (np0 == 2) ATT_ISSUE_TILE(); }
    for (int ui = F.vcu; ui < NU; ui += F.G) {
        int h, rows, base, r0; decodeA(ui, h, rows, base, r0);
        const int rs_lo = clampi(r0 - 4, 0, rows - 8), rs_hi = clampi(r0 - 1, 0, rows - 8) + 8, T = rs_hi - rs_lo;
        const int rA = r0 + 2 * rp, r = rA + (r32 >> 4);
        const int rs_r = clampi(r - 4, 0, rows - 8), k0 = rotA(rs_lo, T);
        const int rs_w0 = clampi(rA - 4, 0, rows - 8), rs_w1 = clampi(rA - 3, 0, rows - 8) + 8;
        if (h != cur_h) { ATT_WAIT_BAR(0); build_rpb(F, L, h); cur_h = h; ATT_WAIT_BAR(0); }
        f32x16 o[2]; o[0] = f32x16{}; o[1] = f32x16{}; float lsum = 0.f;
        bf16x8 qr[4];
        const int un = (ui + F.G < NU) ? ui + F.G : ui;
        int ss = 0;
        for (int t = 0; t < T; ++ss) {
            const int n = (T - t >= 2) ? 2 : 1;
            { int w_ = vb.since_pair; if (ss == 0 && vb.since_q < w_) w_ = vb.since_q; wait_bar(w_); }
            if (ss == 0) ATT_QFRAGS();
            const int np = more ? ((cur.T - cur.t >= 2) ? 2 : 1) : 0;
            if (np >= 1) ATT_ISSUE_TILE();
#pragma unroll
            for (int i = 0; i < 2; ++i) if (i < n) {
                const LAS char* buf = L + L_KV + ((rslot + i) & (NS - 1)) * BUF_BYTES;
                const int kr = rowA(rs_lo, T, k0, t + i);
                const bool valid = kr >= rs_r && kr < rs_r + 8; const int trow = valid ? kr - r + 7 : 15;
                const LAS float* tab = rpbL + (trow * 64 + 16 + cw - c + 15 + 4 * hi);
                if (DO_COMPUTE && kr >= rs_w0 && kr < rs_w1) subtile<true>(buf, koff, buf + voff, tab, colmask, qr, o, lsum);
                if (i == 0 && np >= 2) ATT_ISSUE_TILE();
            }
            if (ss == 0) {
#pragma unroll
                for (int i = 0; i < 4; ++i) ATT_A_PIECE(F.ZA, ui, zdst, i);
                vb.issued(4); vb.since_z = 0; }
            if (ss == 1) {
#pragma unroll
                for (int i = 0; i < 4; ++i) ATT_A_PIECE(F.QA, un, qdst, i);
                vb.issued(4); vb.since_q = 0; }
            rslot = (rslot + n) & (NS - 1); t += n;
        }
        { auto rr = __builtin_amdgcn_permlane32_swap(__float_as_uint(lsum), __float_as_uint(lsum), false, false); lsum = __uint_as_float(rr[0]) + __uint_as_float(rr[1]); }
        const int tok0 = base + rA * 64 + c0;
        wait_vm(vb.since_z);
        if (DO_EPI) { wave_epilogue(L, w, lane, o, lsum, F.XN, tok0, tok0 + 64, h * 64); vb.issued(4); }
    }
    ATT_WAIT_BAR(0);
#undef ATT_ISSUE_TILE
#undef ATT_A_PIECE
}

__device__ __forceinline__ void decodeB(int ui, int& kvh, int& Ls, int& base, int& p0) {
    int seq, pb;
    if (ui < 1024) { seq = ui >> 7; kvh = (ui >> 6) & 1; pb = ui & 63; Ls = SEQ_P; base = seq * SEQ_P; }
    else { const int u2 = ui - 1024; seq = u2 >> 8; kvh = (u2 >> 7) & 1; pb = u2 & 127; Ls = SEQ_S; base = MP + seq * SEQ_S; }
    p0 = 64 * pb;
}
struct CursorB {
    int u, t, T; const bf16* pk; const bf16* pv;
    __device__ __forceinline__ void load_unit(const Frame& F, int klo, int vlo) {
        int kvh, Ls, base, p0; decodeB(u, kvh, Ls, base, p0);
        int t_lo = 0, t_hi = 5; if (p0 < 128) t_lo = (128 - p0) >> 6; if (p0 + 192 > Ls) t_hi = 5 - ((p0 + 192 - Ls) >> 6);
        t = t_lo; T = t_hi;
        const long tok = (long)base + p0 - 128 + 64 * t_lo;
        pk = F.KVB + tok * 256 + kvh * 64 + klo; pv = F.KVB + tok * 256 + 128 + kvh * 64 + vlo;
    }
    __device__ __forceinline__ void advance(const Frame& F, int klo, int vlo, int NU) {
        if (t + 1 < T) { ++t; pk += 64 * 256; pv += 64 * 256; }
        else if (u + F.G < NU) { u += F.G; load_unit(F, klo, vlo); }
    }
};

__device__ __forceinline__ void phase_B(Frame& F, LAS char* L) {
    const int lane = F.lane, w = F.wave, r32 = lane & 31, hi = lane >> 5;
    const int gq = w >> 1, half = w & 1;
    int koff[4];
#pragma unroll
    for (int d0 = 0; d0 < 4; ++d0) koff[d0] = r32 * 128 + (((2 * d0 + hi) ^ ((r32 >> 1) & 7)) << 4);
    const int voff = KB_BYTES + (4 * hi + ((lane & 15) >> 2)) * 64 + ((lane >> 4) & 1) * 32 + (lane & 3) * 8;
    const int krow = 8 * w + (lane >> 3), klo = krow * 256 + (((lane & 7) ^ ((krow >> 1) & 7)) << 3);
    const int vlo = (16 * (w & 3) + (lane >> 2)) * 256 + (w >> 2) * 32 + (lane & 3) * 8;
    const unsigned lds0 = (unsigned)(uintptr_t)L;
    const unsigned kdst = lds0 + L_KV + w * 1024, vdst = lds0 + L_KV + KB_BYTES + (w >> 2) * DHS + (w & 3) * 1024;
    const unsigned qdst = lds0 + L_Q + w * 4096, zdst = lds0 + L_ZO + w * 4096;
    const int qz_lane = (lane >> 3) * 512 + (lane & 7) * 8;
    const LAS float* t5L = (const LAS float*)(L + L_T5);
    const float M0b = ((const LAS float*)(L + L_RED))[48];
    const float sink_e0 = __builtin_amdgcn_exp2f(F.sink[gq] * pg8::LOG2E - M0b), sink_e1 = __builtin_amdgcn_exp2f(F.sink[4 + gq] * pg8::LOG2E - M0b);
    const f32x16 dummy = f32x16{};
    const int NU = 3072;
    CursorB cur; cur.u = F.vcu; cur.load_unit(F, klo, vlo);
#define ATT_B_PIECE(P, uu, dst, i) do { int kvh_, Ls_, base_, p0_; decodeB((uu), kvh_, Ls_, base_, p0_); \
        glds16((P) + (size_t)(base_ + p0_ + 32 * half + 8 * (i)) * 512 + (kvh_ * 4 + gq) * 64 + qz_lane, (unsigned)__builtin_amdgcn_readfirstlane((dst) + (i) * 1024)); } while (0)
    VmBook vb; vb.init();
#pragma unroll
    for (int i = 0; i < 4; ++i) ATT_B_PIECE(F.QB, F.vcu, qdst, i);
    vb.issued(4); vb.since_q = 0;
    bool more = true; int wslot = 0, rslot = 0;
#define ATT_ISSUE_TILE() do { ATT_DMA(cur, wslot); wslot = (wslot + 1) & (NS - 1); vb.issued(2); vb.since_pair = 0; \
        if (cur.t + 1 < cur.T) { ++cur.t; cur.pk += 64 * 256; cur.pv += 64 * 256; } else if (cur.u + F.G < NU) { cur.u += F.G; cur.load_unit(F, klo, vlo); } else { more = false; } } while (0)
    { const int np0 = (cur.T - cur.t >= 2) ? 2 : 1; ATT_ISSUE_TILE(); if (np0 == 2) ATT_ISSUE_TILE(); }
    for (int ui = F.vcu; ui < NU; ui += F.G) {
        int kvh, Ls, base, p0; decodeB(ui, kvh, Ls, base, p0);
        const int h = kvh * 4 + gq, pq = p0 + 32 * half, qpos = pq + r32;
        int t_lo = 0, t_hi = 5; if (p0 < 128) t_lo = (128 - p0) >> 6; if (p0 + 192 > Ls) t_hi = 5 - ((p0 + 192 - Ls) >> 6);
        f32x16 o[2]; o[0] = f32x16{}; o[1] = f32x16{}; float lsum = 0.f;
        bf16x8 qr[4];
        const int un = (ui + F.G < NU) ? ui + F.G : ui;
        int ss = 0;
        for (int t = t_lo; t < t_hi; ++ss) {
            const int n = (t_hi - t >= 2) ? 2 : 1;
            { int w_ = vb.since_pair; if (ss == 0 && vb.since_q < w_) w_ = vb.since_q; wait_bar(w_); }
            if (ss == 0) ATT_QFRAGS();
            const int np = more ? ((cur.T - cur.t >= 2) ? 2 : 1) : 0;
            if (np >= 1) ATT_ISSUE_TILE();
#pragma unroll
            for (int i = 0; i < 2; ++i) if (i < n) {
                const LAS char* buf = L + L_KV + ((rslot + i) & (NS - 1)) * BUF_BYTES;
                const LAS float* tab0 = t5L + (h * 384 + (p0 - 128 + 64 * (t + i)) - qpos + 192 + 4 * hi);
                subtile<false>(buf, koff, buf + voff, tab0, dummy, qr, o, lsum);
                if (i == 0 && np >= 2) ATT_ISSUE_TILE();
                subtile<false>(buf + 4096, koff, buf + voff + 2048, tab0 + 32, dummy, qr, o, lsum);
                if (i == 0) {
                    if (ss == 0) {
#pragma unroll
                        for (int k = 0; k < 4; ++k) ATT_B_PIECE(F.ZB, ui, zdst, k);
                        vb.issued(4); vb.since_z = 0; }
                    if (ss == 1) {
#pragma unroll
                        for (int k = 0; k < 4; ++k) ATT_B_PIECE(F.QB, un, qdst, k);
                        vb.issued(4); vb.since_q = 0; }
                }
            }
            rslot = (rslot + n) & (NS - 1); t += n;
        }
        { auto rr = __builtin_amdgcn_permlane32_swap(__float_as_uint(lsum), __float_as_uint(lsum), false, false); lsum = __uint_as_float(rr[0]) + __uint_as_float(rr[1]); }
        lsum += kvh ? sink_e1 : sink_e0;
        const int tok0 = base + pq;
        wait_vm(vb.since_z);
        wave_epilogue(L, w, lane, o, lsum, F.XN, tok0, tok0 + 16, 512 + h * 64); vb.issued(4);
    }
    ATT_WAIT_BAR(0);
#undef ATT_ISSUE_TILE
#undef ATT_B_PIECE
}
#undef ATT_DMA
#undef ATT_QFRAGS
}

#ifndef MK_N_LAUNCHES
#define MK_N_LAUNCHES 1
#endif
constexpr int N_PHASES = 5;
constexpr int N_LAUNCHES = MK_N_LAUNCHES;
struct Args { const float* in[14]; float* out; unsigned char* ws; int ph_lo, ph_hi; };
__global__ void __launch_bounds__(NWAVES * 64, 2) enc_fwd(Args args) {
    extern __shared__ __attribute__((aligned(16))) unsigned char lds[];
    Frame F;
    F.lds = (LAS unsigned char*)lds;
    F.MISC = (volatile LAS unsigned*)(F.lds + MISC_OFF);
    F.tid = threadIdx.x; F.lane = F.tid & 63; F.wave = __builtin_amdgcn_readfirstlane(F.tid >> 6);
    F.G = gridDim.x; { const int bx = blockIdx.x; F.vcu = (F.G % 8 == 0) ? (bx % 8) * (F.G / 8) + bx / 8 : bx; }
    unsigned char* ws = args.ws;
    F.ctl = (gu32*)(ws + WS_CTL);
    F.xp = args.in[0]; F.xs = args.in[1]; F.norm_g = args.in[2]; F.w_in = args.in[3]; F.qn_a = args.in[4]; F.kn_a = args.in[5]; F.rpb = args.in[6];
    F.qn_b = args.in[7]; F.kn_b = args.in[8]; F.sink = args.in[9]; F.w_o_a = args.in[10]; F.w_o_b = args.in[11]; F.w_out = args.in[12]; F.t5 = args.in[13];
    F.out = args.out;
    F.Win_t = (bf16*)(ws + WS_WIN); F.Wo_t = (bf16*)(ws + WS_WO); F.Wout_t = (bf16*)(ws + WS_WOUT);
    F.XN = (bf16*)(ws + WS_XN); F.QA = (bf16*)(ws + WS_QA); F.KA = (bf16*)(ws + WS_KA); F.VA = (bf16*)(ws + WS_VA); F.ZA = (bf16*)(ws + WS_ZA);
    F.QB = (bf16*)(ws + WS_QB); F.ZB = (bf16*)(ws + WS_ZB); F.KVB = (bf16*)(ws + WS_KVB); F.MRG = (bf16*)(ws + WS_MRG); F.XN8 = ws + WS_XN8; F.WG8 = ws + WS_WG8; F.RSC = (float*)(ws + WS_RSC); F.CS = (float*)(ws + WS_RSC + 512 * 1024);
    bf16* Gt = (bf16*)args.out;
    for (int u = F.tid; u < (LDS_BYTES - LDSCTL_OFF) / 4; u += NWAVES * 64) ((LAS unsigned*)(F.lds + LDSCTL_OFF))[u] = 0u;
    __syncthreads();
    XcdBarrier bar; bar.bar = (unsigned*)(F.ctl + CW_BAR); bar.x = 0; bar.st = nullptr;
    if (N_LAUNCHES == 1) bar = xcd_barrier_post((unsigned*)(F.ctl + CW_BAR), F.MISC + 8);
    const int lo = args.ph_lo, hi = args.ph_hi;
#define IN(k) (lo <= (k) && (k) < hi)
#define SEAM(k) do { if (IN(k) && IN((k) + 1)) xcd_barrier(bar); } while (0)

    if (IN(0)) { p0_prologue(F); SEAM(0); }
    if (IN(1)) {
        { pg8::Gemm g{(const bf16*)F.XN8, (const bf16*)F.WG8, 512, 512, 512}; pg8::StaticOrder S; S.init(M, NI8, F.G, (int)blockIdx.x);
          LAS float* csL = (LAS float*)(F.lds + RING_BYTES); LAS float* wL = csL + NI8;
          for (int i = F.tid; i < NI8; i += NWAVES * 64) csL[i] = F.CS[i];
          if (F.tid < 256) { const float* wsrc = (F.tid < 64) ? F.qn_a : (F.tid < 128) ? F.kn_a : (F.tid < 192) ? F.qn_b : F.kn_b; wL[F.tid] = wsrc[F.tid & 63]; }
          __syncthreads();
          pg8::EpiProjI8 E{F.QA, F.KA, F.VA, F.ZA, F.QB, F.KVB, F.ZB, (unsigned char*)Gt, wL, F.RSC, csL, wL + 256};
          pg8::gemm_phase<pg8::EpiProjI8, pg8::StaticOrder, true, true, true>(F.lds + RING_OFF, g, S, E); }
        SEAM(1);
    }
    if (IN(2)) {
#if defined(ATT_NAIVE)
        attn_naive_A(F); attn_naive_B(F);
#else
        LAS char* L = (LAS char*)(F.lds + RING_OFF);
        att::setup(F, L); att::phase_A(F, L); att::phase_B(F, L);
#endif
        SEAM(2);
    }
    if (IN(3)) {
        pg8::Gemm g{F.XN, F.Wo_t, DM, DM, 512}; pg8::StaticOrder S; S.init(M, DM, F.G, (int)blockIdx.x, 2);
        pg8::EpiMerge E{F.MRG, (const unsigned char*)Gt};
        pg8::gemm_phase<pg8::EpiMerge, pg8::StaticOrder, true, true>(F.lds + RING_OFF, g, S, E);
        SEAM(3);
    }
    if (IN(4)) {
        pg8::Gemm g{F.MRG, F.Wout_t, DM, DM, DM}; pg8::StaticOrder S; S.init(M, DM, F.G, (int)blockIdx.x);
        pg8::EpiOut E{F.xp, F.xs, F.out, MP};
        pg8::gemm_phase<pg8::EpiOut, pg8::StaticOrder, true, true>(F.lds + RING_OFF, g, S, E);
    }
#undef IN
#undef SEAM
}

extern "C" void kernel_launch(void* const* d_in, const int* in_sizes, int n_in, void* d_out, int out_size, void* d_ws, size_t ws_size, hipStream_t stream) {
    static int grid = 0;
    if (grid == 0) {
        if (n_in != 14 || in_sizes[0] != MP * DM || in_sizes[1] != MS * DM || out_size != M * DM || ws_size < WS_END) {
            fprintf(stderr, "kernel_launch: unexpected shapes: n_in %d in0 %d in1 %d out %d ws %zu (need %zu); nothing launched\n", n_in, n_in > 0 ? in_sizes[0] : -1, n_in > 1 ? in_sizes[1] : -1, out_size, ws_size, (size_t)WS_END); grid = -1; return; }
        int dev = 0, cus = 0, per_cu = 0;
        if (hipGetDevice(&dev) != hipSuccess || hipDeviceGetAttribute(&cus, hipDeviceAttributeMultiprocessorCount, dev) != hipSuccess) { fprintf(stderr, "kernel_launch: device query failed\n"); grid = -1; return; }
        if (hipFuncSetAttribute((const void*)enc_fwd, hipFuncAttributeMaxDynamicSharedMemorySize, LDS_BYTES) != hipSuccess) { fprintf(stderr, "kernel_launch: hipFuncSetAttribute failed\n"); grid = -1; return; }
        if (hipOccupancyMaxActiveBlocksPerMultiprocessor(&per_cu, (const void*)enc_fwd, NWAVES * 64, LDS_BYTES) != hipSuccess || per_cu < 1) {
            fprintf(stderr, "kernel_launch: occupancy query reports %d workgroups per CU; nothing launched\n", per_cu); (void)hipGetLastError(); grid = -1; return; }
        grid = cus;
    }
    if (grid < 0) return;
    if (hipMemsetAsync((char*)d_ws + WS_CTL, 0, CTL_ZERO_BYTES, stream) != hipSuccess) { fprintf(stderr, "kernel_launch: memset failed\n"); return; }
    Args a{};
    for (int i = 0; i < 14; ++i) a.in[i] = (const float*)d_in[i];
    a.out = (float*)d_out; a.ws = (unsigned char*)d_ws;
    if (N_LAUNCHES == 1) {
        a.ph_lo = 0; a.ph_hi = N_PHASES;
        void* kargs[] = {&a};
        hipError_t e = hipLaunchCooperativeKernel((const void*)enc_fwd, dim3(grid), dim3(NWAVES * 64), kargs, LDS_BYTES, stream);
        if (e != hipSuccess) fprintf(stderr, "kernel_launch: cooperative launch failed: %s (grid %d)\n", hipGetErrorString(e), grid);
    } else {
        for (int li = 0; li < N_PHASES; ++li) {
            a.ph_lo = li; a.ph_hi = li + 1;
            hipLaunchKernelGGL(enc_fwd, dim3(grid), dim3(NWAVES * 64), LDS_BYTES, stream, a);
        }
    }
}
```

Before: 1.382 ms.

## Retune tile orders, gate quantization, RMSNorm pipelining and attention setup across phases

Bundles many unrelated tweaks in one change. It adds reversed, global and rotated tile orderings to the GEMM scheduler and carries gate bytes from the first merge half into the second so they are not reloaded. It rewrites the DPP swap as cndmask_dpp, packs u8 gates with cvt_pk_u8 and changes the gate quantization offset. It also double-buffers the RMSNorm row loads, computes the T5 table once to global memory instead of per workgroup, pads the rpb LDS rows, staggers attention row groups, and shrinks the per-call control memset. The goals are less redundant work, fewer bank conflicts and better cache locality, at the cost of a slightly different quantization rounding.

```diff
diff --git a/kernel.hip b/kernel.hip
--- a/kernel.hip
+++ b/kernel.hip
@@ -18,14 +18,19 @@
 struct Gemm { const bf16_t* A; const bf16_t* Bt; int lda, ldb, K; };
 
 struct StaticOrder {
-    int nM, nN, nwg, G, c, ks;
+    int nM, nN, nwg, G, c, ks, rev = 0, glob = 0, rot = 0;
     __host__ __device__ void init(int M, int N, int G_, int c_, int ks_ = 1) { nM = M / BM; nN = N / BM; nwg = nM * nN; G = G_; c = c_; ks = ks_; }
     __host__ __device__ bool next(int i, Unit& u) const {
         const int it = (ks == 2) ? (i >> 1) : i; u.kh = (ks == 2) ? (i & 1) : 0;
-        const long L = (long)it * G + c; if (L >= nwg) return false;
+        if ((long)it * G + c >= nwg) return false;
+        if (glob) {
+            const int r = rev ? (nwg / G - 1 - it) : it; u.pm = 64 * r + 8 * (c & 7) + ((c >> 3) & 7); u.pn = c >> 6; return true; }
+        const long L = (long)(rev ? (nwg / G - 1 - it) : it) * G + c;
         int wgid = (int)L; { const int q = nwg / NXCD, r = nwg % NXCD, xcd = wgid % NXCD, off = wgid / NXCD; wgid = (xcd < r ? xcd * (q + 1) : r * (q + 1) + (xcd - r) * q) + off; }
         const int nig = WGM * nN, gid = wgid / nig, fm = gid * WGM, gsz = (nM - fm) < WGM ? (nM - fm) : WGM;
-        u.pm = fm + ((wgid % nig) % gsz); u.pn = (wgid % nig) / gsz; return true;
+        u.pm = fm + ((wgid % nig) % gsz); u.pn = (wgid % nig) / gsz;
+        if (rot) { const unsigned long long t = (u.pn < 12) ? 0x2c8911c04f0b80dull : 0xc5d14944ce6ull; u.pn = (int)((t >> (5 * (u.pn < 12 ? u.pn : u.pn - 12))) & 31u); }
+        return true;
     }
     __device__ __forceinline__ void a_ready(const Unit&) const {}
     __device__ __forceinline__ void done(const Unit&) const {}
@@ -39,11 +44,23 @@
 constexpr float C2 = 0.125f * 1.4426950408889634f;
 constexpr float LOG2E = 1.4426950408889634f;
 
-__device__ __forceinline__ void swap8(u32x4& a, u32x4& b, bool up) {
-    const u32x4 send = up ? a : b; u32x4 recv;
-#pragma unroll
-    for (int k = 0; k < 4; ++k) recv[k] = (unsigned)__builtin_amdgcn_mov_dpp((int)send[k], 0x128, 0xf, 0xf, false);
-    const u32x4 first = up ? recv : a, second = up ? b : recv; a = first; b = second;
+__device__ __forceinline__ void swap8(u32x4& a, u32x4& b, bool  ) {
+    unsigned a0, a1, a2, a3, b0, b1, b2, b3;
+    asm volatile("s_nop 1\n\t"
+                 "s_mov_b32 vcc_lo, 0xff00ff00\n\t"
+                 "s_mov_b32 vcc_hi, 0xff00ff00\n\t"
+                 "v_cndmask_b32_dpp %4, %8, %12, vcc row_ror:8 row_mask:0xf bank_mask:0xf\n\t"
+                 "v_cndmask_b32_dpp %5, %9, %13, vcc row_ror:8 row_mask:0xf bank_mask:0xf\n\t"
+                 "v_cndmask_b32_dpp %6, %10, %14, vcc row_ror:8 row_mask:0xf bank_mask:0xf\n\t"
+                 "v_cndmask_b32_dpp %7, %11, %15, vcc row_ror:8 row_mask:0xf bank_mask:0xf\n\t"
+                 "s_not_b64 vcc, vcc\n\t"
+                 "v_cndmask_b32_dpp %0, %12, %8, vcc row_ror:8 row_mask:0xf bank_mask:0xf\n\t"
+                 "v_cndmask_b32_dpp %1, %13, %9, vcc row_ror:8 row_mask:0xf bank_mask:0xf\n\t"
+                 "v_cndmask_b32_dpp %2, %14, %10, vcc row_ror:8 row_mask:0xf bank_mask:0xf\n\t"
+                 "v_cndmask_b32_dpp %3, %15, %11, vcc row_ror:8 row_mask:0xf bank_mask:0xf"
+                 : "=&v"(a0), "=&v"(a1), "=&v"(a2), "=&v"(a3), "=&v"(b0), "=&v"(b1), "=&v"(b2), "=&v"(b3)
+                 : "v"(a.x), "v"(a.y), "v"(a.z), "v"(a.w), "v"(b.x), "v"(b.y), "v"(b.z), "v"(b.w) : "vcc", "scc");
+    a = (u32x4){a0, a1, a2, a3}; b = (u32x4){b0, b1, b2, b3};
 }
 __device__ __forceinline__ void swap8f(f32x4& a, f32x4& b, bool up) { u32x4 x = __builtin_bit_cast(u32x4, a), y = __builtin_bit_cast(u32x4, b); swap8(x, y, up); a = __builtin_bit_cast(f32x4, x); b = __builtin_bit_cast(f32x4, y); }
 
@@ -107,11 +124,11 @@
                         f32x4 x = __builtin_convertvector(__builtin_bit_cast(i32x4, acc[g >> 2][bj][g & 3][n]), f32x4) * (csv[bj][n] * rsc);
 #pragma unroll
                         for (int i = 0; i < 4; ++i) x[i] = __builtin_amdgcn_exp2f(x[i]);
-                        x = x + 1.0f;
+                        x = x * (1.0f / 255.0f) + (1.0f / 255.0f);
 #pragma unroll
                         for (int i = 0; i < 4; ++i) x[i] = __builtin_amdgcn_rcpf(x[i]);
-                        x = x * 255.0f + 0.5f;
-                        o[bj * 2 + n] = (unsigned)x[0] | ((unsigned)x[1] << 8) | ((unsigned)x[2] << 16) | ((unsigned)x[3] << 24); }
+                        unsigned pk = __builtin_amdgcn_cvt_pk_u8_f32(x[0], 0u, 0u); pk = __builtin_amdgcn_cvt_pk_u8_f32(x[1], 1u, pk); pk = __builtin_amdgcn_cvt_pk_u8_f32(x[2], 2u, pk); pk = __builtin_amdgcn_cvt_pk_u8_f32(x[3], 3u, pk);
+                        o[bj * 2 + n] = pk; }
                 __builtin_nontemporal_store(o, (u32x4*)(gp + g * 8192));
             }
             return;
@@ -168,34 +185,38 @@
 struct EpiMerge {
     static constexpr bool PERM = true, AFTER_DRAIN = false;
     bf16_t* U; const unsigned char* G8;
-    struct Pre {}; __device__ __forceinline__ void preload(Pre&, const Unit&, int, int, int, int) const {}
+    static constexpr int KEEP = 6;
+    struct Pre { u32x4 qb[KEEP]; };
+    __device__ __forceinline__ void preload(Pre&, const Unit&, int, int, int, int) const {}
     __device__ __forceinline__ static f32x4 ub4(unsigned w) { return (f32x4){(float)(w & 255u), (float)((w >> 8) & 255u), (float)((w >> 16) & 255u), (float)(w >> 24)}; }
-    __device__ __forceinline__ void mid(f32x4 (&acc)[2][2][4][2], const Unit& u, int wr, int wc, int fr, int fq) const {
+    __device__ __forceinline__ void mid(f32x4 (&acc)[2][2][4][2], const Unit& u, int wr, int wc, int fr, int fq, Pre& pre) const {
         const unsigned char* ga = G8 + (size_t)(u.pm * 8 + u.pn) * 65536 + (size_t)(((wr * 4 + wc) * 64) + fq * 16 + fr) * 16;
         const unsigned char* gb = ga + 4 * 65536;
         u32x4 qa = *(const u32x4*)ga, qb = *(const u32x4*)gb;
 #pragma unroll
         for (int c = 0; c < 8; ++c) {
-            const u32x4 ca = qa, cb = qb;
+            const u32x4 ca = qa, cb = qb; if (c < KEEP) pre.qb[c] = cb;
             if (c + 1 < 8) { qa = *(const u32x4*)(ga + (c + 1) * 8192); qb = *(const u32x4*)(gb + (c + 1) * 8192); }
 #pragma unroll
             for (int bj = 0; bj < 2; ++bj)
 #pragma unroll
-                for (int n = 0; n < 2; ++n) { const f32x4 a = ub4(ca[bj * 2 + n]); f32x4 b = ub4(cb[bj * 2 + n]);
-#pragma unroll
-                    for (int i = 0; i < 4; ++i) b[i] = __builtin_amdgcn_rcpf(fmaxf(b[i], 1.0f));
+                for (int n = 0; n < 2; ++n) { const f32x4 a = ub4(ca[bj * 2 + n]) + 0.5f; f32x4 b = ub4(cb[bj * 2 + n]) + 0.5f;
+#pragma unroll
+                    for (int i = 0; i < 4; ++i) b[i] = __builtin_amdgcn_rcpf(b[i]);
                     acc[c >> 2][bj][c & 3][n] = acc[c >> 2][bj][c & 3][n] * (a * b); }
         }
     }
-    __device__ __forceinline__ void operator()(f32x4 (&acc)[2][2][4][2], const Unit& u, int wr, int wc, int fr, int fq, const Pre&) const {
-        if (u.kh == 0) { mid(acc, u, wr, wc, fr, fq); return; }
-        const unsigned char* gb = G8 + (size_t)(u.pm * 8 + 4 + u.pn) * 65536 + (size_t)(((wr * 4 + wc) * 64) + fq * 16 + fr) * 16;
+    __device__ __forceinline__ void operator()(f32x4 (&acc)[2][2][4][2], const Unit& u, int wr, int wc, int fr, int fq, Pre& pre) const {
+        if (u.kh == 0) { mid(acc, u, wr, wc, fr, fq, pre); return; }
         const bool up = (fr & 8) != 0;
         const int col0 = u.pn * BM + wc * 64 + 8 * fq + (up ? 32 : 0);
         const size_t rowb = (size_t)(u.pm * BM + wr * 64 + (fr & 7));
+        const unsigned char* gb = G8 + (size_t)(u.pm * 8 + 4 + u.pn) * 65536 + (size_t)(((wr * 4 + wc) * 64) + fq * 16 + fr) * 16;
         u32x4 qb[8];
 #pragma unroll
-        for (int c = 0; c < 8; ++c) qb[c] = *(const u32x4*)(gb + c * 8192);
+        for (int c = KEEP; c < 8; ++c) qb[c] = *(const u32x4*)(gb + c * 8192);
+#pragma unroll
+        for (int c = 0; c < KEEP; ++c) qb[c] = pre.qb[c];
 #pragma unroll
         for (int ai = 0; ai < 2; ++ai)
 #pragma unroll
@@ -204,7 +225,7 @@
 #pragma unroll
                 for (int bj = 0; bj < 2; ++bj)
 #pragma unroll
-                    for (int n = 0; n < 2; ++n) v[bj][n] = acc[ai][bj][m][n] * (__builtin_elementwise_max(ub4(qb[ai * 4 + m][bj * 2 + n]), (f32x4){1.f, 1.f, 1.f, 1.f}) * (1.0f / 255.0f));
+                    for (int n = 0; n < 2; ++n) v[bj][n] = acc[ai][bj][m][n] * (ub4(qb[ai * 4 + m][bj * 2 + n]) * (1.0f / 255.0f) + (0.5f / 255.0f));
                 u32x4 o0, o1;
                 o0.x = cvt_pk_bf16(v[0][0][0], v[0][0][1]); o0.y = cvt_pk_bf16(v[0][0][2], v[0][0][3]); o0.z = cvt_pk_bf16(v[0][1][0], v[0][1][1]); o0.w = cvt_pk_bf16(v[0][1][2], v[0][1][3]);
                 o1.x = cvt_pk_bf16(v[1][0][0], v[1][0][1]); o1.y = cvt_pk_bf16(v[1][0][2], v[1][0][3]); o1.z = cvt_pk_bf16(v[1][1][0], v[1][1][1]); o1.w = cvt_pk_bf16(v[1][1][2], v[1][1][3]);
@@ -370,7 +391,7 @@
 constexpr int DM = 1024, DIN = 5376, SEQ_P = 4096, SEQ_S = 8192, NB = 8;
 constexpr int MP = NB * SEQ_P, MS = NB * SEQ_S, M = MP + MS;
 constexpr size_t MiB = 1u << 20;
-constexpr size_t WS_CTL = 0, CTL_ZERO_BYTES = 1 * MiB;
+constexpr size_t WS_CTL = 0, CTL_ZERO_BYTES = 32768;
 constexpr size_t WS_WIN = 2 * MiB, WS_WO = 13 * MiB, WS_WOUT = 15 * MiB;
 constexpr size_t WS_XN = 32 * MiB;
 constexpr size_t WS_QA = 224 * MiB, WS_KA = 320 * MiB, WS_VA = 416 * MiB, WS_ZA = 512 * MiB, WS_QB = 608 * MiB, WS_ZB = 704 * MiB, WS_KVB = 800 * MiB;
@@ -401,6 +422,7 @@
 #define XB_TOP      3328
 #define XB_TOPGEN   3392
 #define XCD_BAR_WORDS 3456
+static_assert((size_t)(CW_BAR + XCD_BAR_WORDS) * 4 <= CTL_ZERO_BYTES, "the per-call memset covers the barrier words");
 #define XB_SPIN_CAP (1u << 18)
 
 __device__ __forceinline__ unsigned xb_ld(unsigned* p)              { return __hip_atomic_load(p, __ATOMIC_RELAXED, __HIP_MEMORY_SCOPE_AGENT); }
@@ -534,16 +556,14 @@
 __device__ __forceinline__ float wave_sum_dpp(float x) { WRED_STEP(wr_add, x, 0xB1); WRED_STEP(wr_add, x, 0x4E); WRED_STEP(wr_add, x, 0x124); WRED_STEP(wr_add, x, 0x128); WRED_SWAP(wr_add, x, 16); WRED_SWAP(wr_add, x, 32); return x; }
 __device__ __forceinline__ float wave_max_dpp(float x) { WRED_STEP(wr_max, x, 0xB1); WRED_STEP(wr_max, x, 0x4E); WRED_STEP(wr_max, x, 0x124); WRED_STEP(wr_max, x, 0x128); WRED_SWAP(wr_max, x, 16); WRED_SWAP(wr_max, x, 32); return x; }
 template <int NR>
-__device__ __forceinline__ void rms_rows(const float* const (&xrow)[NR], const float* g, bf16* const (&orow)[NR], unsigned char* const (&o8row)[NR], float* const (&rsc)[NR], int lane) {
-    f32x4 v[NR][4];
+__device__ __forceinline__ void rms_load(f32x4 (&v)[NR][4], const float* const (&xrow)[NR], int lane) {
 #pragma unroll
     for (int r = 0; r < NR; ++r) { const GAS f32x4* xr = (const GAS f32x4*)xrow[r] + lane;
 #pragma unroll
         for (int j = 0; j < 4; ++j) v[r][j] = __builtin_nontemporal_load(xr + 64 * j); }
-    const GAS f32x4* gr = (const GAS f32x4*)g + lane;
-    f32x4 gv[4];
-#pragma unroll
-    for (int j = 0; j < 4; ++j) gv[j] = gr[64 * j];
+}
+template <int NR>
+__device__ __forceinline__ void rms_finish(f32x4 (&v)[NR][4], const f32x4 (&gv)[4], unsigned char* const (&o8row)[NR], float* const (&rsc)[NR], int lane) {
     float ss[NR], am[NR];
 #pragma unroll
     for (int r = 0; r < NR; ++r) { f32x4 s4 = v[r][0] * v[r][0];
@@ -583,12 +603,28 @@
         p0_transpose_item<0>(F.w_out, DM, 0, DM / 32, F.Wout_t, DM, 0, scr, r, F.lane);
     }
     static_assert(M % 4 == 0 && MP % 4 == 0, "row quads");
-    for (int m4 = gw; m4 < M / 4; m4 += NGW) {
-        const float* xr[4]; bf16* orow[4]; unsigned char* o8[4]; float* rsc[4];
-#pragma unroll
-        for (int r = 0; r < 4; ++r) { const int m = 4 * m4 + r; xr[r] = (m < MP) ? F.xp + (size_t)m * DM : F.xs + (size_t)(m - MP) * DM; orow[r] = F.XN + (size_t)m * DM;
-            o8[r] = F.XN8 + (size_t)m * DM; rsc[r] = F.RSC + m; }
-        rms_rows<4>(xr, F.norm_g, orow, o8, rsc, F.lane);
+    f32x4 gv[4];
+    { const GAS f32x4* gr = (const GAS f32x4*)F.norm_g + F.lane;
+#pragma unroll
+      for (int j = 0; j < 4; ++j) gv[j] = gr[64 * j]; }
+    f32x4 va[4][4], vb[4][4];
+    auto xrows = [&](int m4, const float* (&xr)[4]) {
+#pragma unroll
+        for (int r = 0; r < 4; ++r) { const int m = 4 * m4 + r; xr[r] = (m < MP) ? F.xp + (size_t)m * DM : F.xs + (size_t)(m - MP) * DM; } };
+    auto finish = [&](f32x4 (&v)[4][4], int m4) { unsigned char* o8[4]; float* rsc[4];
+#pragma unroll
+        for (int r = 0; r < 4; ++r) { const int m = 4 * m4 + r; o8[r] = F.XN8 + (size_t)m * DM; rsc[r] = F.RSC + m; }
+        rms_finish<4>(v, gv, o8, rsc, F.lane); };
+    auto load = [&](f32x4 (&v)[4][4], int m4) { const float* xr[4]; xrows(m4, xr); __builtin_amdgcn_sched_barrier(0); rms_load<4>(v, xr, F.lane); __builtin_amdgcn_sched_barrier(0); };
+    const int NT = (gw < M / 4) ? (M / 4 - gw + NGW - 1) / NGW : 0;
+    auto row0 = [&](int t) { return gw + t * NGW; };
+    if (NT == 1) { load(va, row0(0)); finish(va, row0(0)); }
+    else if (NT >= 2) {
+        load(va, row0(0)); load(vb, row0(1)); finish(va, row0(0));
+        int t = 1;
+        for (; t + 2 < NT; t += 2) { load(va, row0(t + 1)); finish(vb, row0(t)); load(vb, row0(t + 2)); finish(va, row0(t + 1)); }
+        if (NT - t == 2) { load(va, row0(t + 1)); finish(vb, row0(t)); finish(va, row0(t + 1)); }
+        else finish(vb, row0(t));
     }
 }
 __device__ __forceinline__ int t5_bucket(int rel) {
@@ -693,7 +729,8 @@
 #define ATT_DPF 2
 #endif
 constexpr int DPF = ATT_DPF, NS = 4;
-constexpr int L_KV = 0, L_RPB = 66560, L_T5 = L_RPB + 4096, L_ZO = L_T5 + 12288, L_Q = L_ZO + 32768, L_WSF = L_Q + 32768, L_RED = L_WSF + 2048, L_END = L_RED + 512;
+constexpr int RPB_P = 80;
+constexpr int L_KV = 0, L_RPB = 66560, L_T5 = L_RPB + 16 * RPB_P * 4, L_ZO = L_T5 + 12288, L_Q = L_ZO + 32768, L_WSF = L_Q + 32768, L_RED = L_WSF + 2048, L_END = L_RED + 512;
 static_assert(NS * BUF_BYTES <= L_RPB && L_END <= ATT_LDS_BYTES, "attention LDS map");
 __device__ __forceinline__ constexpr int crow(int r, int hi) { return (r & 3) + 8 * (r >> 2) + 4 * hi; }
 __device__ __forceinline__ unsigned cvtpk(float lo, float hi) { f32x2_t v = {lo, hi}; bf16x2_t b = __builtin_convertvector(v, bf16x2_t); return __builtin_bit_cast(unsigned, b); }
@@ -718,10 +755,11 @@
         for (int r = 0; r < 16; ++r) s[r] += colmask[r]; }
 #pragma unroll
     for (int d0 = 0; d0 < 4; ++d0) s = __builtin_amdgcn_mfma_f32_32x32x16_bf16(kf[d0], qr[d0], s, 0, 0, 0);
-    float a0 = 0.f, a1 = 0.f;
-#pragma unroll
-    for (int r = 0; r < 16; r += 2) { s[r] = __builtin_amdgcn_exp2f(s[r]); s[r + 1] = __builtin_amdgcn_exp2f(s[r + 1]); a0 += s[r]; a1 += s[r + 1]; }
-    lsum += a0 + a1;
+    typedef float f32x2_ __attribute__((ext_vector_type(2)));
+    f32x2_ a01 = {0.f, 0.f};
+#pragma unroll
+    for (int r = 0; r < 16; r += 2) { s[r] = __builtin_amdgcn_exp2f(s[r]); s[r + 1] = __builtin_amdgcn_exp2f(s[r + 1]); a01 += (f32x2_){s[r], s[r + 1]}; }
+    lsum += a01[0] + a01[1];
     v4u pw0, pw1;
     pw0.x = cvtpk(s[0], s[1]); pw0.y = cvtpk(s[2], s[3]); pw0.z = cvtpk(s[4], s[5]); pw0.w = cvtpk(s[6], s[7]);
     pw1.x = cvtpk(s[8], s[9]); pw1.y = cvtpk(s[10], s[11]); pw1.z = cvtpk(s[12], s[13]); pw1.w = cvtpk(s[14], s[15]);
@@ -741,9 +779,12 @@
     if (hi == 0) wsf[r32] = __builtin_amdgcn_rcpf(l);
     LDS_WAIT();
 #pragma unroll
-    for (int r = 0; r < 16; ++r) { const int orow = crow(r, 0) + 4 * hi; const float rl = wsf[orow];
-#pragma unroll
-        for (int dh = 0; dh < 2; ++dh) { const int idx = orow * 64 + dh * 32 + r32; const float z = bf2f(stg[idx]); stg[idx] = (bf16)f2bf(o[dh][r] * rl * z * pg8::sigmoidf_(z)); } }
+    for (int r = 0; r < 16; r += 2) {
+        const int orow0 = crow(r, 0) + 4 * hi, orow1 = crow(r + 1, 0) + 4 * hi; const float rl0 = wsf[orow0], rl1 = wsf[orow1];
+#pragma unroll
+        for (int dh = 0; dh < 2; ++dh) { const int i0 = orow0 * 64 + dh * 32 + r32, i1 = orow1 * 64 + dh * 32 + r32; const float z0 = bf2f(stg[i0]), z1 = bf2f(stg[i1]);
+            const unsigned pk = pg8::cvt_pk_bf16(o[dh][r] * rl0 * z0 * pg8::sigmoidf_(z0), o[dh][r + 1] * rl1 * z1 * pg8::sigmoidf_(z1));
+            stg[i0] = (bf16)(pk & 0xffffu); stg[i1] = (bf16)(pk >> 16); } }
     LDS_WAIT();
 #pragma unroll
     for (int i = 0; i < 4; ++i) { const int row = i * 8 + (lane >> 3), ch = lane & 7; const int tok = (row < 16 ? tok0 : tok1 - 16) + row;
@@ -752,7 +793,7 @@
     LDS_WAIT();
 }
 
-__device__ __forceinline__ void setup(Frame& F, LAS char* L) {
+__device__ __forceinline__ void setup_global(Frame& F, LAS char* L, float* T5G) {
     const int tid = F.tid; LAS float* red = (LAS float*)(L + L_RED);
     float mx[6] = {0.f, 0.f, 0.f, 0.f, 0.f, 0.f};
     if (tid < 64) { mx[0] = fabsf(F.qn_a[tid]); mx[1] = fabsf(F.kn_a[tid]); mx[2] = fabsf(F.qn_b[tid]); mx[3] = fabsf(F.kn_b[tid]); }
@@ -767,13 +808,19 @@
 #pragma unroll
         for (int w = 0; w < NWAVES; ++w) v = fmaxf(v, red[w * 6 + k]); mx[k] = v; }
     const float M0a = pg8::C2 * 64.f * mx[0] * mx[1] + pg8::LOG2E * mx[4], M0b = pg8::C2 * 64.f * mx[2] * mx[3] + pg8::LOG2E * mx[5];
-    LAS float* t5L = (LAS float*)(L + L_T5);
     for (int i = tid; i < 8 * 384; i += NWAVES * 64) { const int h = i / 384, rel = (i % 384) - 192; const int n = rel < 0 ? -rel : rel;
-        t5L[i] = (n <= 128) ? F.t5[t5_bucket(rel) * 8 + h] * pg8::LOG2E - M0b : -INFINITY; }
+        T5G[i] = (n <= 128) ? F.t5[t5_bucket(rel) * 8 + h] * pg8::LOG2E - M0b : -INFINITY; }
     __syncthreads();
-    if (tid == 0) { red[48] = M0b; red[49] = M0a; }
+    if (tid == 0) { T5G[3072] = M0b; T5G[3073] = M0a; }
     __syncthreads();
 }
+__device__ __forceinline__ void setup(Frame& F, LAS char* L, const float* T5G) {
+    LAS float* red = (LAS float*)(L + L_RED); LAS float* t5L = (LAS float*)(L + L_T5);
+    for (int i = F.tid; i < 8 * 384; i += NWAVES * 64) t5L[i] = T5G[i];
+    if (F.tid == 0) { red[48] = T5G[3072]; red[49] = T5G[3073]; }
+    __syncthreads();
+}
+
 
 __device__ __forceinline__ void glds16(const void* gsrc, unsigned lds_dst) { unsigned keep;
     asm volatile("s_mov_b32 %0, m0\n\ts_mov_b32 m0, %2\n\ts_nop 0\n\tglobal_load_lds_dwordx4 %1, off\n\ts_mov_b32 m0, %0" : "=&s"(keep) : "v"(gsrc), "s"(lds_dst) : "memory"); }
@@ -798,15 +845,15 @@
 
 __device__ __forceinline__ void decodeA(int ui, int& h, int& rows, int& base, int& r0) {
     int seq, rg;
-    if (ui < 1024) { seq = ui >> 7; h = (ui >> 4) & 7; rg = ui & 15; rows = SEQ_P / 64; base = seq * SEQ_P; }
-    else { const int u2 = ui - 1024; seq = u2 >> 8; h = (u2 >> 5) & 7; rg = u2 & 31; rows = SEQ_S / 64; base = MP + seq * SEQ_S; }
+    if (ui < 1024) { seq = ui >> 7; h = (ui >> 4) & 7; rg = ((ui & 15) + 4 * (ui >> 8)) & 15; rows = SEQ_P / 64; base = seq * SEQ_P; }
+    else { const int u2 = ui - 1024; seq = u2 >> 8; h = (u2 >> 5) & 7; rg = ((u2 & 31) + 4 * seq + 2) & 31; rows = SEQ_S / 64; base = MP + seq * SEQ_S; }
     r0 = 4 * rg;
 }
 __device__ __forceinline__ void build_rpb(Frame& F, LAS char* L, int h) {
     LAS float* rpbL = (LAS float*)(L + L_RPB); const float M0a = ((const LAS float*)(L + L_RED))[49];
     for (int i = F.tid; i < 16 * 64; i += NWAVES * 64) { const int row = i >> 6, col = i & 63;
         float v = 0.f; if (row == 15) v = -INFINITY; else if (col >= 16 && col <= 46) v = F.rpb[(h * 15 + row) * 31 + (col - 16)] * pg8::LOG2E - M0a;
-        rpbL[i] = v; }
+        rpbL[row * RPB_P + col] = v; }
 }
 __device__ __forceinline__ int rotA(int a, int T) { const int r0 = ((a + 11) / 12) * 12; return (r0 < a + T) ? r0 - a : 0; }
 __device__ __forceinline__ int rowA(int a, int T, int k0, int p) { return (p < T - k0) ? a + k0 + p : a + p - (T - k0); }
@@ -881,7 +928,7 @@
                 const LAS char* buf = L + L_KV + ((rslot + i) & (NS - 1)) * BUF_BYTES;
                 const int kr = rowA(rs_lo, T, k0, t + i);
                 const bool valid = kr >= rs_r && kr < rs_r + 8; const int trow = valid ? kr - r + 7 : 15;
-                const LAS float* tab = rpbL + (trow * 64 + 16 + cw - c + 15 + 4 * hi);
+                const LAS float* tab = rpbL + (trow * RPB_P + 16 + cw - c + 15 + 4 * hi);
                 if (DO_COMPUTE && kr >= rs_w0 && kr < rs_w1) subtile<true>(buf, koff, buf + voff, tab, colmask, qr, o, lsum);
                 if (i == 0 && np >= 2) ATT_ISSUE_TILE();
             }
@@ -1033,9 +1080,11 @@
 #define IN(k) (lo <= (k) && (k) < hi)
 #define SEAM(k) do { if (IN(k) && IN((k) + 1)) xcd_barrier(bar); } while (0)
 
-    if (IN(0)) { p0_prologue(F); SEAM(0); }
+    float* T5G = (float*)(ws + WS_RSC + 1024 * 1024);
+    if (IN(0)) { p0_prologue(F); if (F.vcu == F.G - 1) { __syncthreads(); att::setup_global(F, (LAS char*)(F.lds + RING_OFF), T5G); } SEAM(0); }
     if (IN(1)) {
-        { pg8::Gemm g{(const bf16*)F.XN8, (const bf16*)F.WG8, 512, 512, 512}; pg8::StaticOrder S; S.init(M, NI8, F.G, (int)blockIdx.x);
+        { pg8::Gemm g{(const bf16*)F.XN8, (const bf16*)F.WG8, 512, 512, 512}; pg8::StaticOrder S; S.init(M, NI8, F.G, (int)blockIdx.x); S.rot = 1;
+
           LAS float* csL = (LAS float*)(F.lds + RING_BYTES); LAS float* wL = csL + NI8;
           for (int i = F.tid; i < NI8; i += NWAVES * 64) csL[i] = F.CS[i];
           if (F.tid < 256) { const float* wsrc = (F.tid < 64) ? F.qn_a : (F.tid < 128) ? F.kn_a : (F.tid < 192) ? F.qn_b : F.kn_b; wL[F.tid] = wsrc[F.tid & 63]; }
@@ -1049,18 +1098,19 @@
         attn_naive_A(F); attn_naive_B(F);
 #else
         LAS char* L = (LAS char*)(F.lds + RING_OFF);
-        att::setup(F, L); att::phase_A(F, L); att::phase_B(F, L);
+        att::setup(F, L, T5G); att::phase_A(F, L); att::phase_B(F, L);
 #endif
         SEAM(2);
     }
     if (IN(3)) {
         pg8::Gemm g{F.XN, F.Wo_t, DM, DM, 512}; pg8::StaticOrder S; S.init(M, DM, F.G, (int)blockIdx.x, 2);
+        if (F.G == 256) { S.glob = 1; S.rev = 1; }
         pg8::EpiMerge E{F.MRG, (const unsigned char*)Gt};
         pg8::gemm_phase<pg8::EpiMerge, pg8::StaticOrder, true, true>(F.lds + RING_OFF, g, S, E);
         SEAM(3);
     }
     if (IN(4)) {
-        pg8::Gemm g{F.MRG, F.Wout_t, DM, DM, DM}; pg8::StaticOrder S; S.init(M, DM, F.G, (int)blockIdx.x);
+        pg8::Gemm g{F.MRG, F.Wout_t, DM, DM, DM}; pg8::StaticOrder S; S.init(M, DM, F.G, (int)blockIdx.x); if (F.G == 256) { S.glob = 1; S.rev = 0; }
         pg8::EpiOut E{F.xp, F.xs, F.out, MP};
         pg8::gemm_phase<pg8::EpiOut, pg8::StaticOrder, true, true>(F.lds + RING_OFF, g, S, E);
     }
```

Measured after the change: 1.351 ms. 1.02x faster.
